# Performance work log

Hardware: AMD Instinct MI355X
Metric: run time of the kernel (lower is better)

Reference implementation:

```python
"""Two consecutive layers of a hybrid causal decoder trunk, run for a prompt group and a sample group that share all weights.

Layer 0 (even): RMSNorm -> one combined input projection whose columns feed two parallel head groups:
  A  gated DeltaNet: 4 heads, dk = dv = 128, width-4 causal depthwise conv + SiLU on q/k/v, L2-normalised q/k,
     per-head decay g = -exp(A_log) * softplus(a + dt_bias), per-head beta, delta rule
     S_t = exp(g_t) S_{t-1} + beta_t k_t (v_t - exp(g_t) S_{t-1}^T k_t)^T,  o_t = S_t^T q_t,
     per-head RMSNorm * silu(z) output gate; chunked WY form (prompt) / per-token recurrence (sample), identical math.
  B  RG-LRU: width 512, GeLU gate branch, width-4 causal depthwise conv, block-diagonal (8 blocks) gates,
     h_t = a_t h_{t-1} + sqrt(1 - a_t^2) (i_t x_t),  a_t = sigmoid(L)^(8 r_t), associative scan over positions.
  outputs concatenated (512 + 512) -> one output projection -> residual add.
Layer 1 (odd): RMSNorm -> sliding-window GQA (16 q heads, 4 kv heads, head dim 64): query t reads keys t-128..t,
  ALiBi bias -m_h (t - s), learned per-head sink logit in the softmax denominator -> output projection -> residual add.
Every layer: RMSNorm -> SwiGLU FFN (hidden 2816) -> residual add.  One final RMSNorm.

Inputs (NA = (DEPTH+1)//2 even layers, NC = DEPTH//2 odd layers, LB = min(128, PAST_LEN)):
  x_prompt (BATCH, SEQ, D_MODEL)          positions 0..SEQ-1
  x_sample (DEC_BATCH, DEC_SEQ, D_MODEL)  positions PAST_LEN..PAST_LEN+DEC_SEQ-1
  state_gdn      (NA, DEC_BATCH, 4, 128, 128)   gated DeltaNet matrix state
  state_gdn_conv (NA, DEC_BATCH, 3, 1536)       last 3 pre-conv q/k/v rows
  state_lru      (NA, DEC_BATCH, 512)           RG-LRU hidden state
  state_lru_conv (NA, DEC_BATCH, 3, 512)        last 3 pre-conv RG-LRU input rows
  cache_swa_k, cache_swa_v (NC, DEC_BATCH, LB, 4, 64)  last LB key / value rows of the window
  then the weights.
Output tuple (14 arrays):
  y_prompt (BATCH, SEQ, D_MODEL), y_sample (DEC_BATCH, DEC_SEQ, D_MODEL),
  prompt states: gdn (NA,BATCH,4,128,128), gdn_conv (NA,BATCH,3,1536), lru (NA,BATCH,512),
                 lru_conv (NA,BATCH,3,512), swa_k (NC,BATCH,128,4,64), swa_v (NC,BATCH,128,4,64),
  sample states: the same six arrays with DEC_BATCH in place of BATCH and LB window rows.
"""
import math
import jax
import jax.numpy as jnp
from jax import lax

D_MODEL = 1024
BATCH = 16
SEQ = 2048
DEPTH = 2
DEC_BATCH = 128
DEC_SEQ = 1
PAST_LEN = 16384

N_AB = (DEPTH + 1) // 2
N_C = DEPTH // 2

CONV_WIDTH = 4
GDN_HEADS = 4
GDN_DK = 128
GDN_DV = 128
GDN_CHUNK = 64
GDN_QK_W = GDN_HEADS * GDN_DK
GDN_QKV_W = 2 * GDN_QK_W + GDN_HEADS * GDN_DV
GDN_V_W = GDN_HEADS * GDN_DV
LRU_WIDTH = D_MODEL // 2
LRU_BLOCKS = 8
LRU_BW = LRU_WIDTH // LRU_BLOCKS
LRU_C = 8.0
AB_IN_W = GDN_QKV_W + GDN_V_W + 2 * GDN_HEADS + 2 * LRU_WIDTH
AB_MIX_W = GDN_V_W + LRU_WIDTH
SWA_HEADS = 16
SWA_KV_HEADS = 4
SWA_GROUP = SWA_HEADS // SWA_KV_HEADS
SWA_HEAD_DIM = 64
WINDOW = 128
SWA_KV_W = SWA_KV_HEADS * SWA_HEAD_DIM
SWA_OUT_W = SWA_HEADS * SWA_HEAD_DIM
SWA_QKV_W = SWA_OUT_W + 2 * SWA_KV_W
D_FF = -(-8 * D_MODEL // (3 * 256)) * 256
NORM_EPS = 1e-6


def rmsnorm(x, w):
    xf = x.astype(jnp.float32)
    y = xf * lax.rsqrt(jnp.mean(xf * xf, axis=-1, keepdims=True) + NORM_EPS)
    return (y * w.astype(jnp.float32)).astype(x.dtype)


def l2norm(x):
    return x * lax.rsqrt(jnp.sum(x * x, axis=-1, keepdims=True) + NORM_EPS)


def causal_conv(x, buf, w, b=None):
    xp = jnp.concatenate([buf.astype(x.dtype), x], axis=1)
    y = lax.conv_general_dilated(xp, w[:, None, :].astype(x.dtype), window_strides=(1,), padding='VALID',
                                 dimension_numbers=('NWC', 'WIO', 'NWC'), feature_group_count=x.shape[-1])
    if b is not None:
        y = y + b.astype(x.dtype)
    return y, xp[:, xp.shape[1] - (CONV_WIDTH - 1):]


def gdn_chunked(q, k, v, beta, g, s0):
    bsz, t, h, dk = q.shape
    dv = v.shape[-1]
    c = GDN_CHUNK
    n = t // c

    def blk(a):
        return jnp.moveaxis(a.reshape((bsz, n, c, h) + a.shape[3:]), 3, 1)

    q, k, v, beta, g = blk(q), blk(k), blk(v), blk(beta), blk(g)
    gam = jnp.cumsum(g, axis=-1)
    causal = jnp.tril(jnp.ones((c, c), dtype=bool))
    strict = jnp.tril(jnp.ones((c, c), dtype=bool), -1)
    decay = jnp.exp(jnp.where(causal, gam[..., :, None] - gam[..., None, :], -jnp.inf))
    kk = jnp.einsum('bhnid,bhnjd->bhnij', k, k)
    a_mat = jnp.where(strict, beta[..., None] * kk * decay, 0.0) + jnp.eye(c, dtype=q.dtype)
    rhs = jnp.concatenate([beta[..., None] * v, (beta * jnp.exp(gam))[..., None] * k], axis=-1)
    sol = lax.linalg.triangular_solve(a_mat, rhs, left_side=True, lower=True, unit_diagonal=True)
    w_val, w_key = sol[..., :dv], sol[..., dv:]
    qk = jnp.einsum('bhnid,bhnjd->bhnij', q, k) * decay
    q_dec = q * jnp.exp(gam)[..., None]
    k_tail = k * jnp.exp(gam[..., -1:] - gam)[..., None]
    g_tot = jnp.exp(gam[..., -1])

    def step(s, xs):
        wv, wk, qkn, qd, kt, gt = xs
        u = wv - jnp.einsum('bhcd,bhde->bhce', wk, s)
        o = jnp.einsum('bhcd,bhde->bhce', qd, s) + jnp.einsum('bhcj,bhje->bhce', qkn, u)
        s = s * gt[..., None, None] + jnp.einsum('bhcd,bhce->bhde', kt, u)
        return s, o

    xs = tuple(jnp.moveaxis(a, 2, 0) for a in (w_val, w_key, qk, q_dec, k_tail, g_tot))
    s_fin, o = lax.scan(step, s0, xs)
    o = jnp.transpose(o, (1, 0, 3, 2, 4)).reshape(bsz, t, h, dv)
    return o, s_fin


def gdn_stepwise(q, k, v, beta, g, s0):
    def step(s, xs):
        qt, kt, vt, bt, gt = xs
        s = s * jnp.exp(gt)[..., None, None]
        pred = jnp.einsum('bhd,bhde->bhe', kt, s)
        s = s + jnp.einsum('bhd,bhe->bhde', kt, bt[..., None] * (vt - pred))
        return s, jnp.einsum('bhd,bhde->bhe', qt, s)

    xs = tuple(jnp.swapaxes(a, 0, 1) for a in (q, k, v, beta, g))
    s_fin, o = lax.scan(step, s0, xs)
    return jnp.swapaxes(o, 0, 1), s_fin


def rglru(x, h0, wa, ba, wx, bx, lam):
    bsz, t, w = x.shape
    xb = x.reshape(bsz, t, LRU_BLOCKS, LRU_BW)
    r = jax.nn.sigmoid(jnp.einsum('btni,nij->btnj', xb, wa).reshape(bsz, t, w) + ba)
    i = jax.nn.sigmoid(jnp.einsum('btni,nij->btnj', xb, wx).reshape(bsz, t, w) + bx)
    log_a = -LRU_C * r * jax.nn.softplus(-lam)
    a = jnp.exp(log_a)
    b = jnp.sqrt(-jnp.expm1(2.0 * log_a)) * (i * x)

    def comb(lhs, rhs):
        return lhs[0] * rhs[0], rhs[0] * lhs[1] + rhs[1]

    a_cum, hs = lax.associative_scan(comb, (a, b), axis=1)
    hs = hs + a_cum * h0[:, None, :]
    return hs, hs[:, -1]


def mixer_ab(hn, w_in, conv_gdn_w, a_log, dt_bias, gdn_norm_w, conv_lru_w, conv_lru_b, lru_wa, lru_ba,
             lru_wx, lru_bx, lru_lambda, w_out, s0, gdn_buf, h0, lru_buf, chunked):
    f32 = jnp.float32
    bsz, t, _ = hn.shape
    c1 = GDN_QKV_W
    c2 = c1 + GDN_V_W
    c3 = c2 + GDN_HEADS
    c4 = c3 + GDN_HEADS
    c5 = c4 + LRU_WIDTH
    proj = hn @ w_in
    qkv, z, b_in, a_in, gate_in, xr_in = jnp.split(proj, [c1, c2, c3, c4, c5], axis=-1)
    qkv, gdn_buf_new = causal_conv(qkv, gdn_buf, conv_gdn_w)
    qkv = jax.nn.silu(qkv).astype(f32)
    q = l2norm(qkv[..., :GDN_QK_W].reshape(bsz, t, GDN_HEADS, GDN_DK)) * GDN_DK ** -0.5
    k = l2norm(qkv[..., GDN_QK_W:2 * GDN_QK_W].reshape(bsz, t, GDN_HEADS, GDN_DK))
    v = qkv[..., 2 * GDN_QK_W:].reshape(bsz, t, GDN_HEADS, GDN_DV)
    beta = jax.nn.sigmoid(b_in.astype(f32))
    g = -jnp.exp(a_log.astype(f32)) * jax.nn.softplus(a_in.astype(f32) + dt_bias.astype(f32))
    core = gdn_chunked if chunked else gdn_stepwise
    o, s_new = core(q, k, v, beta, g, s0.astype(f32))
    o = o * lax.rsqrt(jnp.mean(o * o, axis=-1, keepdims=True) + NORM_EPS) * gdn_norm_w.astype(f32)
    o = o * jax.nn.silu(z.astype(f32).reshape(bsz, t, GDN_HEADS, GDN_DV))
    o = o.reshape(bsz, t, GDN_V_W).astype(hn.dtype)
    xr, lru_buf_new = causal_conv(xr_in, lru_buf, conv_lru_w, conv_lru_b)
    hs, h_new = rglru(xr.astype(f32), h0.astype(f32), lru_wa.astype(f32), lru_ba.astype(f32),
                      lru_wx.astype(f32), lru_bx.astype(f32), lru_lambda.astype(f32))
    y_lru = jax.nn.gelu(gate_in) * hs.astype(hn.dtype)
    out = jnp.concatenate([o, y_lru], axis=-1) @ w_out
    return out, s_new.astype(hn.dtype), gdn_buf_new, h_new.astype(hn.dtype), lru_buf_new


def alibi_slopes():
    return jnp.exp2(-8.0 * jnp.arange(1, SWA_HEADS + 1, dtype=jnp.float32) / SWA_HEADS)


def window_attend(qg, kk, vv, rel, keep, sinks, slopes):
    f32 = jnp.float32
    s = jnp.einsum('bqhgd,bkhd->bhgqk', qg, kk).astype(f32) * SWA_HEAD_DIM ** -0.5
    s = s - slopes.reshape(SWA_KV_HEADS, SWA_GROUP, 1, 1) * rel.astype(f32)
    s = jnp.where(keep, s, -jnp.inf)
    sink = sinks.astype(f32).reshape(SWA_KV_HEADS, SWA_GROUP, 1, 1)
    m = jnp.maximum(jnp.max(s, axis=-1, keepdims=True), sink)
    p = jnp.exp(s - m)
    p = p / (jnp.sum(p, axis=-1, keepdims=True) + jnp.exp(sink - m))
    return jnp.einsum('bhgqk,bkhd->bqhgd', p.astype(vv.dtype), vv)


def mixer_c(hn, w_qkv, w_out, sinks, k_buf, v_buf):
    bsz, t, _ = hn.shape
    qkv = hn @ w_qkv
    q = qkv[..., :SWA_OUT_W].reshape(bsz, t, SWA_KV_HEADS, SWA_GROUP, SWA_HEAD_DIM)
    k = qkv[..., SWA_OUT_W:SWA_OUT_W + SWA_KV_W].reshape(bsz, t, SWA_KV_HEADS, SWA_HEAD_DIM)
    v = qkv[..., SWA_OUT_W + SWA_KV_W:].reshape(bsz, t, SWA_KV_HEADS, SWA_HEAD_DIM)
    slopes = alibi_slopes()
    if k_buf is None:
        nb = t // WINDOW
        qb = jnp.moveaxis(q.reshape(bsz, nb, WINDOW, SWA_KV_HEADS, SWA_GROUP, SWA_HEAD_DIM), 1, 0)

        def band(a):
            ab = jnp.moveaxis(a.reshape(bsz, nb, WINDOW, SWA_KV_HEADS, SWA_HEAD_DIM), 1, 0)
            prev = jnp.concatenate([jnp.zeros_like(ab[:1]), ab[:-1]], axis=0)
            return jnp.concatenate([prev, ab], axis=2)

        kb, vb = band(k), band(v)
        kj = jnp.arange(2 * WINDOW)[None, :]
        rel = jnp.arange(WINDOW)[:, None] + WINDOW - kj
        in_band = (rel >= 0) & (rel <= WINDOW)

        def one_block(args):
            qn, kn, vn, n = args
            keep = in_band & (n * WINDOW + kj - WINDOW >= 0)
            return window_attend(qn, kn, vn, rel, keep, sinks, slopes)

        o = lax.map(one_block, (qb, kb, vb, jnp.arange(nb)))
        o = jnp.moveaxis(o, 0, 1).reshape(bsz, t, SWA_OUT_W)
        k_new, v_new = k[:, t - WINDOW:], v[:, t - WINDOW:]
    else:
        lb = k_buf.shape[1]
        kk = jnp.concatenate([k_buf.astype(k.dtype), k], axis=1)
        vv = jnp.concatenate([v_buf.astype(v.dtype), v], axis=1)
        rel = (lb + jnp.arange(t))[:, None] - jnp.arange(lb + t)[None, :]
        keep = (rel >= 0) & (rel <= WINDOW)
        o = window_attend(q, kk, vv, rel, keep, sinks, slopes).reshape(bsz, t, SWA_OUT_W)
        k_new, v_new = kk[:, t:], vv[:, t:]
    return o @ w_out, k_new, v_new


def swiglu(hn, w_gate_up, w_down):
    gu = hn @ w_gate_up
    return (jax.nn.silu(gu[..., :D_FF]) * gu[..., D_FF:]) @ w_down


def run_trunk(x, gdn_s, gdn_cb, lru_h, lru_cb, swa_k, swa_v, prm, is_prompt):
    n_s, n_gcb, n_h, n_lcb, n_k, n_v = [], [], [], [], [], []
    ia = 0
    ic = 0
    for layer in range(DEPTH):
        hn = rmsnorm(x, prm['norm_mix'][layer])
        if layer % 2 == 0:
            out, s_new, gcb, h_new, lcb = mixer_ab(
                hn, prm['w_in_ab'][ia], prm['conv_gdn_w'][ia], prm['gdn_a_log'][ia], prm['gdn_dt_bias'][ia],
                prm['gdn_norm_w'][ia], prm['conv_lru_w'][ia], prm['conv_lru_b'][ia], prm['lru_wa'][ia],
                prm['lru_ba'][ia], prm['lru_wx'][ia], prm['lru_bx'][ia], prm['lru_lambda'][ia], prm['w_out_ab'][ia],
                gdn_s[ia], gdn_cb[ia], lru_h[ia], lru_cb[ia], is_prompt)
            n_s.append(s_new)
            n_gcb.append(gcb)
            n_h.append(h_new)
            n_lcb.append(lcb)
            ia += 1
        else:
            kb = None if is_prompt else swa_k[ic]
            vb = None if is_prompt else swa_v[ic]
            out, k_new, v_new = mixer_c(hn, prm['w_qkv_c'][ic], prm['w_out_c'][ic], prm['sinks_c'][ic], kb, vb)
            n_k.append(k_new)
            n_v.append(v_new)
            ic += 1
        x = x + out
        x = x + swiglu(rmsnorm(x, prm['norm_ffn'][layer]), prm['w_gate_up'][layer], prm['w_down'][layer])
    y = rmsnorm(x, prm['norm_final'])
    return (y, jnp.stack(n_s), jnp.stack(n_gcb), jnp.stack(n_h), jnp.stack(n_lcb),
            jnp.stack(n_k), jnp.stack(n_v))


def setup_inputs(seed: int = 0) -> dict:
    key = jax.random.key(seed)
    sub = jax.random.split(key, 32)
    idx = list(range(32))
    f32 = jnp.float32

    def nk():
        return sub[idx.pop()]

    def nrm(shape, scale):
        return jax.random.normal(nk(), shape, f32) * scale

    def gain(shape):
        return 1.0 + nrm(shape, 0.02)

    lb = min(WINDOW, PAST_LEN)
    dt = jnp.exp(jax.random.uniform(nk(), (N_AB, GDN_HEADS), f32, math.log(1e-3), math.log(1e-1)))
    a_pow = jax.random.uniform(nk(), (N_AB, LRU_WIDTH), f32, 0.9, 0.999)
    a_base = a_pow ** (1.0 / LRU_C)
    return {
        'x_prompt': nrm((BATCH, SEQ, D_MODEL), 1.0),
        'x_sample': nrm((DEC_BATCH, DEC_SEQ, D_MODEL), 1.0),
        'state_gdn': nrm((N_AB, DEC_BATCH, GDN_HEADS, GDN_DK, GDN_DV), 0.3),
        'state_gdn_conv': nrm((N_AB, DEC_BATCH, CONV_WIDTH - 1, GDN_QKV_W), 1.0),
        'state_lru': nrm((N_AB, DEC_BATCH, LRU_WIDTH), 0.5),
        'state_lru_conv': nrm((N_AB, DEC_BATCH, CONV_WIDTH - 1, LRU_WIDTH), 1.0),
        'cache_swa_k': nrm((N_C, DEC_BATCH, lb, SWA_KV_HEADS, SWA_HEAD_DIM), 1.0),
        'cache_swa_v': nrm((N_C, DEC_BATCH, lb, SWA_KV_HEADS, SWA_HEAD_DIM), 1.0),
        'norm_mix': gain((DEPTH, D_MODEL)),
        'norm_ffn': gain((DEPTH, D_MODEL)),
        'norm_final': gain((D_MODEL,)),
        'w_in_ab': nrm((N_AB, D_MODEL, AB_IN_W), D_MODEL ** -0.5),
        'conv_gdn_w': nrm((N_AB, CONV_WIDTH, GDN_QKV_W), CONV_WIDTH ** -0.5),
        'gdn_a_log': jnp.log(jax.random.uniform(nk(), (N_AB, GDN_HEADS), f32, 1.0, 16.0)),
        'gdn_dt_bias': dt + jnp.log(-jnp.expm1(-dt)),
        'gdn_norm_w': gain((N_AB, GDN_DV)),
        'conv_lru_w': nrm((N_AB, CONV_WIDTH, LRU_WIDTH), CONV_WIDTH ** -0.5),
        'conv_lru_b': nrm((N_AB, LRU_WIDTH), 0.02),
        'lru_wa': nrm((N_AB, LRU_BLOCKS, LRU_BW, LRU_BW), LRU_BW ** -0.5),
        'lru_ba': nrm((N_AB, LRU_WIDTH), 0.02),
        'lru_wx': nrm((N_AB, LRU_BLOCKS, LRU_BW, LRU_BW), LRU_BW ** -0.5),
        'lru_bx': nrm((N_AB, LRU_WIDTH), 0.02),
        'lru_lambda': jnp.log(a_base) - jnp.log1p(-a_base),
        'w_out_ab': nrm((N_AB, AB_MIX_W, D_MODEL), AB_MIX_W ** -0.5),
        'w_qkv_c': nrm((N_C, D_MODEL, SWA_QKV_W), D_MODEL ** -0.5),
        'w_out_c': nrm((N_C, SWA_OUT_W, D_MODEL), SWA_OUT_W ** -0.5),
        'sinks_c': nrm((N_C, SWA_HEADS), 1.0),
        'w_gate_up': nrm((DEPTH, D_MODEL, 2 * D_FF), D_MODEL ** -0.5),
        'w_down': nrm((DEPTH, D_FF, D_MODEL), D_FF ** -0.5),
    }


def reference(x_prompt, x_sample, state_gdn, state_gdn_conv, state_lru, state_lru_conv, cache_swa_k, cache_swa_v,
              norm_mix, norm_ffn, norm_final, w_in_ab, conv_gdn_w, gdn_a_log, gdn_dt_bias, gdn_norm_w,
              conv_lru_w, conv_lru_b, lru_wa, lru_ba, lru_wx, lru_bx, lru_lambda, w_out_ab, w_qkv_c, w_out_c,
              sinks_c, w_gate_up, w_down):
    prm = dict(norm_mix=norm_mix, norm_ffn=norm_ffn, norm_final=norm_final, w_in_ab=w_in_ab,
               conv_gdn_w=conv_gdn_w, gdn_a_log=gdn_a_log, gdn_dt_bias=gdn_dt_bias, gdn_norm_w=gdn_norm_w,
               conv_lru_w=conv_lru_w, conv_lru_b=conv_lru_b, lru_wa=lru_wa, lru_ba=lru_ba, lru_wx=lru_wx,
               lru_bx=lru_bx, lru_lambda=lru_lambda, w_out_ab=w_out_ab, w_qkv_c=w_qkv_c, w_out_c=w_out_c,
               sinks_c=sinks_c, w_gate_up=w_gate_up, w_down=w_down)
    bp = x_prompt.shape[0]
    dt = x_prompt.dtype
    z_s = jnp.zeros((N_AB, bp, GDN_HEADS, GDN_DK, GDN_DV), dt)
    z_gcb = jnp.zeros((N_AB, bp, CONV_WIDTH - 1, GDN_QKV_W), dt)
    z_h = jnp.zeros((N_AB, bp, LRU_WIDTH), dt)
    z_lcb = jnp.zeros((N_AB, bp, CONV_WIDTH - 1, LRU_WIDTH), dt)
    y_prompt, p_gdn, p_gdn_conv, p_lru, p_lru_conv, p_swa_k, p_swa_v = run_trunk(
        x_prompt, z_s, z_gcb, z_h, z_lcb, None, None, prm, True)
    y_sample, s_gdn, s_gdn_conv, s_lru, s_lru_conv, s_swa_k, s_swa_v = run_trunk(
        x_sample, state_gdn, state_gdn_conv, state_lru, state_lru_conv, cache_swa_k, cache_swa_v, prm, False)
    return (y_prompt, y_sample, p_gdn, p_gdn_conv, p_lru, p_lru_conv, p_swa_k, p_swa_v,
            s_gdn, s_gdn_conv, s_lru, s_lru_conv, s_swa_k, s_swa_v)
```

## Files before the change

kernel.hip:

```cpp
#include <hip/hip_runtime.h>
#include <cstdio>
#include <cstdint>

#define DI __device__ __forceinline__
#define LAS __attribute__((address_space(3)))
typedef unsigned short bf16_t;
typedef short bf16x8 __attribute__((ext_vector_type(8)));
typedef short bf16x4 __attribute__((ext_vector_type(4)));
typedef float f32x2 __attribute__((ext_vector_type(2)));
typedef float f32x4 __attribute__((ext_vector_type(4)));
typedef float f32x16 __attribute__((ext_vector_type(16)));
typedef unsigned u32x2 __attribute__((ext_vector_type(2)));
typedef unsigned u32x4 __attribute__((ext_vector_type(4)));
typedef __bf16 bf16v2 __attribute__((ext_vector_type(2)));

DI unsigned pk2(float a, float b) { bf16v2 v = {(__bf16)a, (__bf16)b}; return __builtin_bit_cast(unsigned, v); }
DI bf16_t f2bf(float a) { __bf16 v = (__bf16)a; return __builtin_bit_cast(bf16_t, v); }
DI float bf2f(unsigned h) { return __uint_as_float(h << 16); }
DI float bflo(unsigned w) { return __uint_as_float(w << 16); }
DI float bfhi(unsigned w) { return __uint_as_float(w & 0xffff0000u); }
DI float wave_sum(float v) {
#pragma unroll
    for (int o = 1; o < 64; o <<= 1) v += __shfl_xor(v, o);
    return v;
}
DI float sigmoidf_(float x) { return __builtin_amdgcn_rcpf(1.f + __expf(-x)); }
DI float siluf_(float x) { return x * __builtin_amdgcn_rcpf(1.f + __expf(-x)); }
DI float softplusf_(float x) { return fmaxf(x, 0.f) + log1pf(__expf(-fabsf(x))); }
DI float gelu_tanh(float x) { const float u = 0.7978845608028654f * (x + 0.044715f * x * x * x); return x * __builtin_amdgcn_rcpf(1.f + __expf(-2.0f * u)); }
#define BAR_LDS() do { asm volatile("s_waitcnt lgkmcnt(0)" ::: "memory"); __builtin_amdgcn_s_barrier(); asm volatile("" ::: "memory"); } while (0)

constexpr int D = 1024, TSEQ = 2048, NBATCH = 16, MP = NBATCH * TSEQ, NS = 128, MREAL = MP + NS, MPAD = 33024;
constexpr int NIN = 3072, FF = 2816, NGU = 2 * FF, NQKV = 1536;
constexpr float EPS = 1e-6f;
constexpr int NCHUNK = 32;
constexpr int NCHUNKS = NBATCH * 4 * NCHUNK;

constexpr size_t O_Y = 0;
constexpr size_t O_PGDN = (size_t)MREAL * D;
constexpr size_t O_PGDNCONV = O_PGDN + (size_t)16 * 4 * 128 * 128;
constexpr size_t O_PLRU = O_PGDNCONV + (size_t)16 * 3 * 1536;
constexpr size_t O_PLRUCONV = O_PLRU + (size_t)16 * 512;
constexpr size_t O_PSWAK = O_PLRUCONV + (size_t)16 * 3 * 512;
constexpr size_t O_PSWAV = O_PSWAK + (size_t)16 * 128 * 256;
constexpr size_t O_SGDN = O_PSWAV + (size_t)16 * 128 * 256;
constexpr size_t O_SGDNCONV = O_SGDN + (size_t)128 * 4 * 128 * 128;
constexpr size_t O_SLRU = O_SGDNCONV + (size_t)128 * 3 * 1536;
constexpr size_t O_SLRUCONV = O_SLRU + (size_t)128 * 512;
constexpr size_t O_SSWAK = O_SLRUCONV + (size_t)128 * 3 * 512;
constexpr size_t O_SSWAV = O_SSWAK + (size_t)128 * 128 * 256;
constexpr size_t O_END = O_SSWAV + (size_t)128 * 128 * 256;
static_assert(O_END == 53518336, "output size");

constexpr size_t MiB = 1u << 20;
constexpr size_t WS_CTL = 0, CTL_BYTES = 65536;
constexpr size_t WS_SS = 1 * MiB;
constexpr size_t SS_STRIDE = (size_t)MPAD * 4;
constexpr size_t WS_BA = 2 * MiB;
constexpr size_t WS_GT = WS_BA + (size_t)MPAD * 8 * 4;
constexpr size_t WS_W = 4 * MiB;
constexpr size_t W_IN = 0, W_OUTAB = W_IN + (size_t)NIN * D, W_GU0 = W_OUTAB + (size_t)D * D, W_GU1 = W_GU0 + (size_t)NGU * D,
                 W_DN0 = W_GU1 + (size_t)NGU * D, W_DN1 = W_DN0 + (size_t)D * FF, W_QKV = W_DN1 + (size_t)D * FF, W_OUTC = W_QKV + (size_t)NQKV * D,
                 W_END = W_OUTC + (size_t)D * D;
static_assert(W_END * 2 <= 50 * MiB, "weights");
constexpr size_t WS_BIG = 54 * MiB;
constexpr size_t BIG_BYTES = (size_t)MPAD * NIN * 2;
constexpr size_t WS_MIX = 250 * MiB;
constexpr size_t WS_XB = 316 * MiB;
constexpr size_t WS_GDNI = WS_XB;
constexpr size_t GDNI_STG = 57344;
constexpr size_t WS_GDNWV = WS_GDNI + (size_t)NCHUNKS * GDNI_STG;
constexpr size_t WS_ZS = WS_GDNWV + (size_t)NCHUNKS * 16384;
constexpr size_t WS_END = WS_ZS + (size_t)NCHUNKS * 16384;
static_assert(WS_BIG + BIG_BYTES <= WS_MIX && WS_MIX + (size_t)MPAD * D * 2 <= WS_XB && WS_END <= 492 * MiB, "ws map");

constexpr int LDS_MISC = 160 * 1024 - 256;
constexpr int LDS_BYTES = 160 * 1024;

#define XB_TMO      128
#define XB_XCNT(j)  (256  + 64 * (j))
#define XB_XSUB(j)  (1280 + 64 * (j))
#define XB_XGEN(j)  (2304 + 64 * (j))
#define XB_TOP      3328
#define XB_TOPGEN   3392
#define XCD_BAR_WORDS 3456
#define XB_SPIN_CAP (1u << 20)
DI unsigned xb_ld(unsigned* p)              { return __hip_atomic_load(p, __ATOMIC_RELAXED, __HIP_MEMORY_SCOPE_AGENT); }
DI unsigned xb_add(unsigned* p, unsigned v) { return __hip_atomic_fetch_add(p, v, __ATOMIC_RELAXED, __HIP_MEMORY_SCOPE_AGENT); }
DI unsigned xb_xcc_id() { return (unsigned)__builtin_amdgcn_s_getreg((3 << 11) | 20) & 0xFu; }
#define XB_SPIN(cond, bar) do { unsigned _sp = 0; while (cond) { __builtin_amdgcn_s_sleep(1); \
    if ((++_sp & 255u) == 0u) { if (xb_ld(&(bar)[XB_TMO])) break; if (_sp > XB_SPIN_CAP) { atomicAdd(&(bar)[XB_TMO], 1u); break; } } } } while (0)
struct XcdBarrier { unsigned* bar; unsigned x; volatile LAS unsigned* st; };
DI XcdBarrier xcd_barrier_post(unsigned* bar, volatile LAS unsigned* st) {
    XcdBarrier b; b.bar = bar; b.x = xb_xcc_id(); b.st = st;
    if (threadIdx.x == 0) (void)xb_add(&bar[XB_XCNT(b.x)], 1u);
    return b;
}
DI void xcd_barrier_complete(unsigned* bar, unsigned x, unsigned& nloc, unsigned& nx) {
    const unsigned G = gridDim.x;
    unsigned sum, cnt, mine, sp = 0u;
    for (;;) {
        sum = 0u; cnt = 0u; mine = 0u;
#pragma unroll
        for (unsigned j = 0; j < 16; ++j) { const unsigned c = xb_ld(&bar[XB_XCNT(j)]); sum += c; cnt += (c > 0u) ? 1u : 0u; mine = (j == x) ? c : mine; }
        if (sum == G) break;
        __builtin_amdgcn_s_sleep(1);
        if ((++sp & 255u) == 0u) { if (xb_ld(&bar[XB_TMO])) break; if (sp > XB_SPIN_CAP) { atomicAdd(&bar[XB_TMO], 1u); break; } }
    }
    nloc = mine > 0u ? mine : 1u; nx = cnt > 0u ? cnt : 1u;
}
DI void xcd_barrier(const XcdBarrier& b) {
    asm volatile("s_waitcnt vmcnt(0)" ::: "memory");
    __syncthreads();
    if (threadIdx.x == 0) {
        unsigned* bar = b.bar;
        __builtin_amdgcn_s_waitcnt(0);
        unsigned nloc = b.st[0], nx = b.st[1];
        if (nloc == 0u) { xcd_barrier_complete(bar, b.x, nloc, nx); b.st[0] = nloc; b.st[1] = nx; }
        const unsigned old = xb_add(&bar[XB_XSUB(b.x)], 1u);
        const unsigned gen = old / nloc;
        if (old + 1u == (gen + 1u) * nloc) {
            __builtin_amdgcn_fence(__ATOMIC_RELEASE, "agent");
            asm volatile("s_waitcnt vmcnt(0)" ::: "memory");
            const unsigned og = xb_add(&bar[XB_TOP], 1u);
            const unsigned tg = og / nx;
            if (og + 1u == (tg + 1u) * nx) xb_add(&bar[XB_TOPGEN], 1u);
            else XB_SPIN(xb_ld(&bar[XB_TOPGEN]) == tg, bar);
            __builtin_amdgcn_fence(__ATOMIC_ACQUIRE, "agent");
            xb_add(&bar[XB_XGEN(b.x)], 1u);
            asm volatile("s_waitcnt vmcnt(0)" ::: "memory");
        } else {
            XB_SPIN(xb_ld(&bar[XB_XGEN(b.x)]) == gen, bar);
            __builtin_amdgcn_fence(__ATOMIC_ACQUIRE, "agent");
            asm volatile("s_waitcnt vmcnt(0)" ::: "memory");
        }
    }
    __syncthreads();
}

struct Params { const float* in[29]; float* out; unsigned char* ws; int ph_lo, ph_hi; };
static_assert(sizeof(Params) == 29 * 8 + 16 + 8, "Params has no padding");
enum { I_XP = 0, I_XS, I_SGDN, I_SGDNCONV, I_SLRU, I_SLRUCONV, I_CK, I_CV, I_NMIX, I_NFFN, I_NFIN, I_WIN, I_CONVG, I_ALOG, I_DTB, I_GNW,
       I_CONVL, I_CONVLB, I_LWA, I_LBA, I_LWX, I_LBX, I_LLAM, I_WOUTAB, I_WQKV, I_WOUTC, I_SINKS, I_WGU, I_WDN };
#ifndef PG8_NT
#define PG8_NT 0
#endif
#if PG8_NT == 1
#define PG8_ST(p_, v_) __builtin_nontemporal_store((v_), (p_))
#else
#define PG8_ST(p_, v_) (*(p_) = (v_))
#endif
#if PG8_NT >= 1
#define PG8_STH(p_, v_) __builtin_nontemporal_store((v_), (p_))
#else
#define PG8_STH(p_, v_) (*(p_) = (v_))
#endif
#ifndef PG8_WGN
#define PG8_WGN 4
#endif
#ifndef PG8_BSTAT
#define PG8_BSTAT 1
#endif
#ifndef PG8_SP2
#define PG8_SP2 1
#endif
#ifndef PG8_ALIGN_EPI
#define PG8_ALIGN_EPI 1
#endif
namespace pg8 {
constexpr int BM = 256, BK = 64, HALF = 128, HTB = HALF * BK * 2, STAGE_BYTES = 8 * HTB, NXCD = 8, WGM = 8;
DI int lds_byte(int r, int c) { const int st = (r >> 4) * 2 + (c >> 5), rr = r & 15, cc = c & 31, ob = rr * 64 + cc * 2; return st * 1024 + (ob ^ (((ob >> 9) & 1) << 5)); }
DI void stage_rc(int b, int& R, int& C) { const int st = b / 1024, sb = b % 1024, swz = sb ^ (((sb >> 9) & 1) << 5); R = (st >> 1) * 16 + swz / 64; C = (st & 1) * 32 + (swz % 64) / 2; }
DI int perm32(int rho) { const int n = rho >> 4, i = rho & 15; return 8 * (i >> 2) + 4 * n + (i & 3); }
struct Unit { int pm, pn; };
struct Gemm { const bf16_t* A; const bf16_t* Bt; int M, N, K; };
struct StaticOrder {
    int nM, nN, nwg, G, c;
    DI void init(int M, int N, int G_, int c_) { nM = M / BM; nN = N / BM; nwg = nM * nN; G = G_; c = c_; }
    DI bool next(int i, Unit& u) const {
        const long L = (long)i * G + c; if (L >= nwg) return false;
        int wgid = (int)L; { const int q = nwg / NXCD, r = nwg % NXCD, xcd = wgid % NXCD, off = wgid / NXCD; wgid = (xcd < r ? xcd * (q + 1) : r * (q + 1) + (xcd - r) * q) + off; }
#if PG8_BSTAT
        const int nig = PG8_WGN * nM, gid = wgid / nig, fn = gid * PG8_WGN, gsz = (nN - fn) < PG8_WGN ? (nN - fn) : PG8_WGN;
        u.pn = fn + ((wgid % nig) % gsz); u.pm = (wgid % nig) / gsz; return true;
#else
        const int nig = WGM * nN, gid = wgid / nig, fm = gid * WGM, gsz = (nM - fm) < WGM ? (nM - fm) : WGM;
        u.pm = fm + ((wgid % nig) % gsz); u.pn = (wgid % nig) / gsz; return true;
#endif
    }
};

struct EpiScaleBf16 {
    static constexpr bool PERM = true;
    bf16_t* O; int ldc; const float* ss; int dry;
    DI void prefetch(float (&pre)[8], const Unit& u, int wr, int fr) const {
#pragma unroll
        for (int k = 0; k < 8; ++k) pre[k] = ss[u.pm * BM + wr * 64 + fr + (k >> 2) * HALF + (k & 3) * 16];
    }
    DI void operator()(const f32x4 (&acc)[2][2][4][2], const Unit& u, int wr, int wc, int fr, int fq, const float (&pre)[8]) const {
        const int row0 = u.pm * BM + wr * 64 + fr, col0 = u.pn * BM + wc * 32 + 8 * fq;
#pragma unroll
        for (int ai = 0; ai < 2; ++ai)
#pragma unroll
            for (int m = 0; m < 4; ++m) {
                const int r = row0 + ai * HALF + m * 16;
                const float rs = rsqrtf(pre[ai * 4 + m] * (1.0f / 1024.0f) + EPS);
                bf16_t* rowp = O + (size_t)r * ldc + col0;
#pragma unroll
                for (int bj = 0; bj < 2; ++bj) {
                    const f32x4 v0 = acc[ai][bj][m][0] * rs, v1 = acc[ai][bj][m][1] * rs;
                    u32x4 w; w.x = pk2(v0[0], v0[1]); w.y = pk2(v0[2], v0[3]); w.z = pk2(v1[0], v1[1]); w.w = pk2(v1[2], v1[3]);
                    if (!dry) PG8_ST((u32x4*)(rowp + bj * HALF), w); else if (w.x == 0x12345679u && w.y == 0x2468ace1u) *(u32x4*)(rowp + bj * HALF) = w;
                }
            }
    }
};
struct EpiSwiglu {
    static constexpr bool PERM = true;
    bf16_t* H; const float* ss;
    DI void prefetch(float (&pre)[8], const Unit& u, int wr, int fr) const {
#pragma unroll
        for (int k = 0; k < 8; ++k) pre[k] = ss[u.pm * BM + wr * 64 + fr + (k >> 2) * HALF + (k & 3) * 16];
    }
    DI void operator()(const f32x4 (&acc)[2][2][4][2], const Unit& u, int wr, int wc, int fr, int fq, const float (&pre)[8]) const {
        const int row0 = u.pm * BM + wr * 64 + fr, col0 = u.pn * HALF + wc * 32 + 8 * fq;
#pragma unroll
        for (int ai = 0; ai < 2; ++ai)
#pragma unroll
            for (int m = 0; m < 4; ++m) {
                const int r = row0 + ai * HALF + m * 16;
                const float rs = rsqrtf(pre[ai * 4 + m] * (1.0f / 1024.0f) + EPS), rs2 = rs * rs, rsl = -1.4426950408889634f * rs;
                float hv[8];
#pragma unroll
                for (int n = 0; n < 2; ++n)
#pragma unroll
                    for (int j = 0; j < 4; ++j) { const float a0 = acc[ai][0][m][n][j];
                        hv[4 * n + j] = (a0 * acc[ai][1][m][n][j]) * rs2 * __builtin_amdgcn_rcpf(1.f + __builtin_amdgcn_exp2f(a0 * rsl)); }
                u32x4 w; w.x = pk2(hv[0], hv[1]); w.y = pk2(hv[2], hv[3]); w.z = pk2(hv[4], hv[5]); w.w = pk2(hv[6], hv[7]);
                PG8_STH((u32x4*)(H + (size_t)r * FF + col0), w);
            }
    }
};
struct EpiResidual {
    static constexpr bool PERM = true;
    const bf16_t* base; bf16_t* XB; float* ss; int dry; LAS unsigned char* lds;
    DI void prefetch(float (&pre)[8], const Unit&, int, int) const {
#pragma unroll
        for (int k = 0; k < 8; ++k) pre[k] = 0.f;
    }
    DI void operator()(const f32x4 (&acc)[2][2][4][2], const Unit& u, int wr, int wc, int fr, int fq, const float (&)[8]) const {
        const int col0 = u.pn * BM + wc * 32 + 8 * fq;
        float qv[8];
#pragma unroll
        for (int ai = 0; ai < 2; ++ai) {
            u32x4 bv[4][2];
#pragma unroll
            for (int m = 0; m < 4; ++m) { const bf16_t* bp = base + (size_t)(u.pm * BM + ai * HALF + wr * 64 + m * 16 + fr) * D + col0;
#pragma unroll
                for (int bj = 0; bj < 2; ++bj) bv[m][bj] = *(const u32x4*)(bp + bj * HALF); }
#pragma unroll
            for (int m = 0; m < 4; ++m) {
                const int r = u.pm * BM + ai * HALF + wr * 64 + m * 16 + fr;
                float q = 0.f;
#pragma unroll
                for (int bj = 0; bj < 2; ++bj) {
                    const u32x4 b4 = bv[m][bj];
                    const f32x4 o0 = (f32x4){bflo(b4.x), bfhi(b4.x), bflo(b4.y), bfhi(b4.y)} + acc[ai][bj][m][0];
                    const f32x4 o1 = (f32x4){bflo(b4.z), bfhi(b4.z), bflo(b4.w), bfhi(b4.w)} + acc[ai][bj][m][1];
                    u32x4 w; w.x = pk2(o0[0], o0[1]); w.y = pk2(o0[2], o0[3]); w.z = pk2(o1[0], o1[1]); w.w = pk2(o1[2], o1[3]);
                    if (dry != 1) PG8_ST((u32x4*)(XB + (size_t)r * D + col0 + bj * HALF), w);
                    q += ((o0[0] * o0[0] + o0[1] * o0[1]) + (o0[2] * o0[2] + o0[3] * o0[3])) + ((o1[0] * o1[0] + o1[1] * o1[1]) + (o1[2] * o1[2] + o1[3] * o1[3]));
                }
                qv[ai * 4 + m] = q;
            }
            asm volatile("" ::: "memory");
        }
#pragma unroll
        for (int k = 0; k < 8; ++k) qv[k] += __shfl_xor(qv[k], 16);
#pragma unroll
        for (int k = 0; k < 8; ++k) qv[k] += __shfl_xor(qv[k], 32);
        LAS float* part = (LAS float*)(lds + STAGE_BYTES);
        if (fq == 0) {
#pragma unroll
            for (int k = 0; k < 8; ++k) part[wc * 256 + (k >> 2) * HALF + wr * 64 + (k & 3) * 16 + fr] = qv[k];
        }
        asm volatile("s_waitcnt lgkmcnt(0)" ::: "memory");
        __builtin_amdgcn_s_barrier();
        if (wr == 0 && dry != 1) { const int row = wc * 64 + fq * 16 + fr;
            atomicAdd(ss + u.pm * BM + row, (part[row] + part[256 + row]) + (part[512 + row] + part[768 + row])); }
    }
};

struct EpiResidualFinal {
    static constexpr bool PERM = true;
    const bf16_t* base; float* Y; const float* w; unsigned long long* slots; LAS unsigned char* lds;
    DI void prefetch(float (&pre)[8], const Unit&, int, int) const {
#pragma unroll
        for (int k = 0; k < 8; ++k) pre[k] = 0.f;
    }
    DI void operator()(f32x4 (&acc)[2][2][4][2], const Unit& u, int wr, int wc, int fr, int fq, const float (&)[8]) const {
        const int col0 = u.pn * BM + wc * 32 + 8 * fq;
        float qv[8];
#pragma unroll
        for (int ai = 0; ai < 2; ++ai) {
            u32x4 bv[4][2];
#pragma unroll
            for (int m = 0; m < 4; ++m) { const bf16_t* bp = base + (size_t)(u.pm * BM + ai * HALF + wr * 64 + m * 16 + fr) * D + col0;
#pragma unroll
                for (int bj = 0; bj < 2; ++bj) bv[m][bj] = *(const u32x4*)(bp + bj * HALF); }
#pragma unroll
            for (int m = 0; m < 4; ++m) {
                float q = 0.f;
#pragma unroll
                for (int bj = 0; bj < 2; ++bj) {
                    const u32x4 b4 = bv[m][bj];
                    const f32x4 o0 = (f32x4){bflo(b4.x), bfhi(b4.x), bflo(b4.y), bfhi(b4.y)} + acc[ai][bj][m][0];
                    const f32x4 o1 = (f32x4){bflo(b4.z), bfhi(b4.z), bflo(b4.w), bfhi(b4.w)} + acc[ai][bj][m][1];
                    acc[ai][bj][m][0] = o0; acc[ai][bj][m][1] = o1;
                    q += ((o0[0] * o0[0] + o0[1] * o0[1]) + (o0[2] * o0[2] + o0[3] * o0[3])) + ((o1[0] * o1[0] + o1[1] * o1[1]) + (o1[2] * o1[2] + o1[3] * o1[3]));
                }
                qv[ai * 4 + m] = q;
            }
            asm volatile("" ::: "memory");
        }
#pragma unroll
        for (int k = 0; k < 8; ++k) qv[k] += __shfl_xor(qv[k], 16);
#pragma unroll
        for (int k = 0; k < 8; ++k) qv[k] += __shfl_xor(qv[k], 32);
        LAS float* part = (LAS float*)(lds + STAGE_BYTES);
        LAS float* rsrow = part + 1024;
        if (fq == 0) {
#pragma unroll
            for (int k = 0; k < 8; ++k) part[wc * 256 + (k >> 2) * HALF + wr * 64 + (k & 3) * 16 + fr] = qv[k];
        }
        asm volatile("s_waitcnt lgkmcnt(0)" ::: "memory");
        __builtin_amdgcn_s_barrier();
        if (wr == 0) {
            const int row = wc * 64 + fq * 16 + fr;
            const float s = (part[row] + part[256 + row]) + (part[512 + row] + part[768 + row]);
            unsigned long long* sl = slots + (size_t)u.pm * 1024 + row;
            __hip_atomic_store(sl + u.pn * 256, ((unsigned long long)__float_as_uint(s) << 32) | 1ull, __ATOMIC_RELAXED, __HIP_MEMORY_SCOPE_AGENT);
            float tot = s;
#pragma unroll
            for (int j = 1; j < 4; ++j) {
                unsigned long long* p = sl + ((u.pn + j) & 3) * 256;
                unsigned long long v = __hip_atomic_load(p, __ATOMIC_RELAXED, __HIP_MEMORY_SCOPE_AGENT);
                for (unsigned sp = 0; (unsigned)v != 1u && sp < (1u << 22); ++sp) { __builtin_amdgcn_s_sleep(1); v = __hip_atomic_load(p, __ATOMIC_RELAXED, __HIP_MEMORY_SCOPE_AGENT); }
                tot += __uint_as_float((unsigned)(v >> 32));
            }
            rsrow[row] = rsqrtf(tot * (1.0f / 1024.0f) + EPS);
        }
        asm volatile("s_waitcnt lgkmcnt(0)" ::: "memory");
        __builtin_amdgcn_s_barrier();
        f32x4 wv[2][2];
#pragma unroll
        for (int bj = 0; bj < 2; ++bj) { wv[bj][0] = *(const f32x4*)(w + col0 + bj * HALF); wv[bj][1] = *(const f32x4*)(w + col0 + bj * HALF + 4); }
#pragma unroll
        for (int ai = 0; ai < 2; ++ai)
#pragma unroll
            for (int m = 0; m < 4; ++m) {
                const int rl = ai * HALF + wr * 64 + m * 16 + fr;
                const float rs = rsrow[rl];
                float* yp = Y + (size_t)(u.pm * BM + rl) * D + col0;
#pragma unroll
                for (int bj = 0; bj < 2; ++bj) {
                    PG8_ST((f32x4*)(yp + bj * HALF), acc[ai][bj][m][0] * rs * wv[bj][0]);
                    PG8_ST((f32x4*)(yp + bj * HALF + 4), acc[ai][bj][m][1] * rs * wv[bj][1]);
                }
            }
    }
};

enum { TAIL_SCALE = 0, TAIL_SWIGLU = 1, TAIL_RES = 2 };
struct TailArgs { const bf16_t* A; const bf16_t* Bt; int K; int N;
                  bf16_t* O; int ldo; const float* ss_in;
                  const bf16_t* base; bf16_t* XB; float* ss_out;
                  int cp_phase; const f32x4* cp_src[2]; f32x4* cp_dst[2]; };
template <int MODE>
DI void gemm_tail(const TailArgs& t, int G) {
    int tid = threadIdx.x; asm volatile("" : "+v"(tid));
    const int lane = tid & 63, wave = __builtin_amdgcn_readfirstlane(tid >> 6), fr = lane & 15, fq = lane >> 4;
    const int NT = t.N / 16, nitems = 8 * NT, K = t.K;
    for (int it = wave * G + (int)blockIdx.x; it < nitems; it += 8 * G) {
        const int mt = it & 7, nt = it >> 3;
        const bf16_t* ap = t.A + (size_t)(MP + 16 * mt + fr) * K + 8 * fq;
        int brow;
        if (MODE == TAIL_SWIGLU) brow = (nt >> 3) * 256 + (nt & 7) * 16 + fr; else brow = 16 * nt + fr;
        const bf16_t* bp = t.Bt + (size_t)brow * K + 8 * fq;
        f32x4 acc0 = (f32x4){0.f, 0.f, 0.f, 0.f}, acc1 = acc0;
        constexpr int KS = (MODE == TAIL_SWIGLU) ? 4 : 8, KB = 32 * KS;
        bf16x8 av[2][KS], bv[2][KS], cv[2][KS];
#define TL_LOAD(buf, kk) do { _Pragma("unroll") for (int ks = 0; ks < KS; ++ks) { av[buf][ks] = *(const bf16x8*)(ap + (kk) + 32 * ks); bv[buf][ks] = *(const bf16x8*)(bp + (kk) + 32 * ks); \
            if (MODE == TAIL_SWIGLU) cv[buf][ks] = *(const bf16x8*)(bp + (size_t)128 * K + (kk) + 32 * ks); } } while (0)
#define TL_MMA(buf) do { _Pragma("unroll") for (int ks = 0; ks < KS; ++ks) { acc0 = __builtin_amdgcn_mfma_f32_16x16x32_bf16(bv[buf][ks], av[buf][ks], acc0, 0, 0, 0); \
            if (MODE == TAIL_SWIGLU) acc1 = __builtin_amdgcn_mfma_f32_16x16x32_bf16(cv[buf][ks], av[buf][ks], acc1, 0, 0, 0); } } while (0)
#define TL_SB __builtin_amdgcn_sched_barrier(0)
        TL_LOAD(0, 0);
        int k0 = 0;
        for (; k0 + 2 * KB <= K; k0 += 2 * KB) { TL_SB; TL_LOAD(1, k0 + KB); TL_SB; TL_MMA(0); TL_SB; if (k0 + 2 * KB < K) TL_LOAD(0, k0 + 2 * KB); TL_SB; TL_MMA(1); }
        TL_SB;
        if (k0 < K) TL_MMA(0);
#undef TL_SB
#undef TL_LOAD
#undef TL_MMA
        const int m = 16 * mt + fr, c = 16 * nt + 4 * fq;
        if (MODE == TAIL_SCALE) {
            const float rs = rsqrtf(t.ss_in[MP + m] * (1.0f / 1024.0f) + EPS);
            *(u32x2*)(t.O + (size_t)(MP + m) * t.ldo + c) = (u32x2){pk2(acc0[0] * rs, acc0[1] * rs), pk2(acc0[2] * rs, acc0[3] * rs)};
        } else if (MODE == TAIL_SWIGLU) {
            const float rs = rsqrtf(t.ss_in[MP + m] * (1.0f / 1024.0f) + EPS);
            float hv[4];
#pragma unroll
            for (int j = 0; j < 4; ++j) { const float g = acc0[j] * rs, up = acc1[j] * rs; hv[j] = g * __builtin_amdgcn_rcpf(1.f + __expf(-g)) * up; }
            *(u32x2*)(t.O + (size_t)(MP + m) * t.ldo + c) = (u32x2){pk2(hv[0], hv[1]), pk2(hv[2], hv[3])};
        } else {
            const u32x2 b2 = *(const u32x2*)(t.base + (size_t)(MP + m) * D + c);
            const f32x4 o = (f32x4){bflo(b2.x), bfhi(b2.x), bflo(b2.y), bfhi(b2.y)} + acc0;
            *(u32x2*)(t.XB + (size_t)(MP + m) * D + c) = (u32x2){pk2(o[0], o[1]), pk2(o[2], o[3])};
            float q = (o[0] * o[0] + o[1] * o[1]) + (o[2] * o[2] + o[3] * o[3]);
            q += __shfl_xor(q, 16); q += __shfl_xor(q, 32);
            if (fq == 0) atomicAdd(t.ss_out + MP + m, q);
        }
    }
    if (MODE == TAIL_RES && t.cp_phase >= 0) {
        const int widx = wave * G + (int)blockIdx.x, nidle = 8 * G - nitems;
        if (widx >= nitems && nidle > 0) {
            const int total = 2 * 128 * 8128, nsl = 4 * nidle, sl = t.cp_phase * nidle + (widx - nitems);
            const int per = (total + nsl - 1) / nsl, p0 = sl * per, p1 = (p0 + per < total) ? p0 + per : total;
            for (int pc = p0 + lane; pc < p1; pc += 64) { const int tsel = pc >= 128 * 8128, off = pc - tsel * 128 * 8128, smp = off / 8128, w = off - smp * 8128;
                (tsel ? t.cp_dst[1] : t.cp_dst[0])[smp * 8192 + w] = (tsel ? t.cp_src[1] : t.cp_src[0])[smp * 8192 + 64 + w]; }
        }
    }
}

DI void gemm_tail_res(const TailArgs& t, int G, LAS unsigned char* lds) {
    int tid = threadIdx.x; asm volatile("" : "+v"(tid));
    const int lane = tid & 63, wave = __builtin_amdgcn_readfirstlane(tid >> 6), fr = lane & 15, fq = lane >> 4;
    const int K = t.K, ntiles = 8 * (t.N / 16), nch = K >> 8, half = wave >> 2, split = wave & 3;
    LAS f32x4* red = (LAS f32x4*)lds;
    for (int pair = (int)blockIdx.x; 2 * pair < ntiles; pair += G) {
        const int tile = 2 * pair + half, mt = tile & 7, nt = tile >> 3;
        const bf16_t* ap = t.A + (size_t)(MP + 16 * mt + fr) * K + 8 * fq;
        const bf16_t* bp = t.Bt + (size_t)(16 * nt + fr) * K + 8 * fq;
        f32x4 acc0 = (f32x4){0.f, 0.f, 0.f, 0.f};
        bf16x8 av[2][8], bv[2][8];
#define TR_LOAD(buf, kk) do { _Pragma("unroll") for (int ks = 0; ks < 8; ++ks) { av[buf][ks] = *(const bf16x8*)(ap + (kk) + 32 * ks); bv[buf][ks] = *(const bf16x8*)(bp + (kk) + 32 * ks); } } while (0)
#define TR_MMA(buf) do { _Pragma("unroll") for (int ks = 0; ks < 8; ++ks) acc0 = __builtin_amdgcn_mfma_f32_16x16x32_bf16(bv[buf][ks], av[buf][ks], acc0, 0, 0, 0); } while (0)
        int c = split;
        if (c < nch) TR_LOAD(0, c * 256);
        while (c < nch) {
            __builtin_amdgcn_sched_barrier(0);
            if (c + 4 < nch) TR_LOAD(1, (c + 4) * 256);
            __builtin_amdgcn_sched_barrier(0);
            TR_MMA(0);
            c += 4; if (c >= nch) break;
            __builtin_amdgcn_sched_barrier(0);
            if (c + 4 < nch) TR_LOAD(0, (c + 4) * 256);
            __builtin_amdgcn_sched_barrier(0);
            TR_MMA(1);
            c += 4;
        }
#undef TR_LOAD
#undef TR_MMA
        if (split > 0) red[(half * 3 + split - 1) * 64 + lane] = acc0;
        __syncthreads();
        if (split == 0) {
            acc0 += (red[(half * 3 + 0) * 64 + lane] + red[(half * 3 + 1) * 64 + lane]) + red[(half * 3 + 2) * 64 + lane];
            const int m = 16 * mt + fr, cc = 16 * nt + 4 * fq;
            const u32x2 b2 = *(const u32x2*)(t.base + (size_t)(MP + m) * D + cc);
            const f32x4 o = (f32x4){bflo(b2.x), bfhi(b2.x), bflo(b2.y), bfhi(b2.y)} + acc0;
            *(u32x2*)(t.XB + (size_t)(MP + m) * D + cc) = (u32x2){pk2(o[0], o[1]), pk2(o[2], o[3])};
            float q = (o[0] * o[0] + o[1] * o[1]) + (o[2] * o[2] + o[3] * o[3]);
            q += __shfl_xor(q, 16); q += __shfl_xor(q, 32);
            if (fq == 0) atomicAdd(t.ss_out + MP + m, q);
        }
        if (2 * (pair + G) < ntiles) __syncthreads();
    }
    if (t.cp_phase >= 0 && split > 0) {
        const int nw = 6 * G, widx = (int)blockIdx.x * 6 + half * 3 + (split - 1);
        const int total = 2 * 128 * 8128, nsl = 4 * nw, sl = t.cp_phase * nw + widx;
        const int per = (total + nsl - 1) / nsl, p0 = sl * per, p1 = (p0 + per < total) ? p0 + per : total;
        for (int pb = p0 + lane; pb < p1; pb += 6 * 64) {
            f32x4 tmp[6];
#pragma unroll
            for (int j = 0; j < 6; ++j) { const int pc = pb + 64 * j; if (pc < p1) { const int tsel = pc >= 128 * 8128, off = pc - tsel * 128 * 8128, smp = off / 8128, w = off - smp * 8128;
                tmp[j] = (tsel ? t.cp_src[1] : t.cp_src[0])[smp * 8192 + 64 + w]; } }
            __builtin_amdgcn_sched_barrier(0);
#pragma unroll
            for (int j = 0; j < 6; ++j) { const int pc = pb + 64 * j; if (pc < p1) { const int tsel = pc >= 128 * 8128, off = pc - tsel * 128 * 8128, smp = off / 8128, w = off - smp * 8128;
                (tsel ? t.cp_dst[1] : t.cp_dst[0])[smp * 8192 + w] = tmp[j]; } }
        }
    }
    __syncthreads();
}

template <class Epi>
DI void gemm_phase(LAS unsigned char* lds, const Gemm g, const StaticOrder& S, const Epi& E) {
    const int tid = threadIdx.x, wid = __builtin_amdgcn_readfirstlane(tid >> 6), lane = tid & 63, wr = wid >> 2, wc = wid & 3, fr = lane & 15, fq = lane >> 4;
    const int K = g.K, nt = K / BK;
    unsigned voffA[2], voffB[2];
#pragma unroll
    for (int i = 0; i < 2; ++i) { int R, C; stage_rc(tid * 16 + i * 8192, R, C); const int Rb = Epi::PERM ? ((R & ~31) + perm32(R & 31)) : R;
        voffA[i] = (unsigned)(R * K + C) * 2u; voffB[i] = (unsigned)(Rb * K + C) * 2u; }
    const size_t kstep = (size_t)(BK * 2);
    const size_t hstep = (size_t)HALF * K * 2;
    const size_t tstep = 2 * hstep;
    const unsigned ldsw = (unsigned)wid * 1024u;
    const int aoff = lds_byte(wr * 64 + fr, fq * 8), boff = lds_byte(wc * 32 + fr, fq * 8);
#define PG8_SA(b, h) (((b) * 2 + (h)) * HTB)
#define PG8_SB(b, h) ((4 + (b) * 2 + (h)) * HTB)
#define PG8_STAGE(bufoff, gbase, voff) do { _Pragma("unroll") for (int _i = 0; _i < 2; ++_i) \
        __builtin_amdgcn_global_load_lds((const unsigned*)((const char*)(gbase) + (voff)[_i]), (LAS unsigned*)(lds + (bufoff) + ldsw + _i * 8192), 16, 0, 0); } while (0)
#define PG8_LDA(dst, b, h) do { _Pragma("unroll") for (int m = 0; m < 4; ++m) _Pragma("unroll") for (int k = 0; k < 2; ++k) dst[m][k] = *(const LAS bf16x8*)(lds + PG8_SA(b, h) + aoff + m * 2048 + k * 1024); } while (0)
#define PG8_LDB(dst, b, h) do { _Pragma("unroll") for (int n = 0; n < 2; ++n) _Pragma("unroll") for (int k = 0; k < 2; ++k) dst[n][k] = *(const LAS bf16x8*)(lds + PG8_SB(b, h) + boff + n * 2048 + k * 1024); } while (0)
#define PG8_MMA(ai, bj, At, Bt) do { __builtin_amdgcn_s_setprio(1); _Pragma("unroll") for (int m = 0; m < 4; ++m) _Pragma("unroll") for (int n = 0; n < 2; ++n) _Pragma("unroll") for (int k = 0; k < 2; ++k) \
        acc[ai][bj][m][n] = __builtin_amdgcn_mfma_f32_16x16x32_bf16(Bt[n][k], At[m][k], acc[ai][bj][m][n], 0, 0, 0); __builtin_amdgcn_s_setprio(0); } while (0)
#define PG8_WAIT_V(n) asm volatile("s_waitcnt vmcnt(" #n ")" ::: "memory")
#define PG8_WAIT_L(n) asm volatile("s_waitcnt lgkmcnt(" #n ")" ::: "memory")
#define PG8_BAR __builtin_amdgcn_s_barrier()
#define PG8_SCHED __builtin_amdgcn_sched_barrier(0)
    Unit cur, nxt; int ui = 0;
    if (!S.next(0, cur)) return;
    f32x4 acc[2][2][4][2];
#pragma unroll
    for (int a = 0; a < 2; ++a)
#pragma unroll
        for (int b = 0; b < 2; ++b)
#pragma unroll
            for (int m = 0; m < 4; ++m)
#pragma unroll
                for (int n = 0; n < 2; ++n) acc[a][b][m][n] = (f32x4){0.f, 0.f, 0.f, 0.f};
    bf16x8 At[4][2], B0[2][2], B1[2][2];
    float pre[8];
    const char* cA = (const char*)g.A + (size_t)cur.pm * tstep; const char* cB = (const char*)g.Bt + (size_t)cur.pn * tstep;
    if (PG8_SP2) {
        PG8_STAGE(PG8_SB(0, 0), cB, voffB); PG8_STAGE(PG8_SB(0, 1), cB + hstep, voffB); PG8_STAGE(PG8_SA(0, 0), cA, voffA); PG8_STAGE(PG8_SA(0, 1), cA + hstep, voffA);
        if (wr == 1) PG8_BAR;
        PG8_WAIT_V(2); PG8_BAR;
        PG8_STAGE(PG8_SB(1, 0), cB + kstep, voffB); PG8_STAGE(PG8_SA(1, 0), cA + kstep, voffA); PG8_STAGE(PG8_SB(1, 1), cB + hstep + kstep, voffB);
        PG8_WAIT_V(6); PG8_BAR;
    } else {
    PG8_STAGE(PG8_SB(0, 0), cB, voffB); PG8_STAGE(PG8_SA(0, 0), cA, voffA); PG8_STAGE(PG8_SB(0, 1), cB + hstep, voffB); PG8_STAGE(PG8_SA(0, 1), cA + hstep, voffA);
    if (wr == 1) PG8_BAR;
    PG8_WAIT_V(4); PG8_BAR;
    PG8_STAGE(PG8_SB(1, 0), cB + kstep, voffB); PG8_STAGE(PG8_SA(1, 0), cA + kstep, voffA); PG8_STAGE(PG8_SB(1, 1), cB + hstep + kstep, voffB);
    PG8_WAIT_V(6); PG8_BAR;
    }
    for (;;) {
        const bool has_next = S.next(ui + 1, nxt);
        const char* nA = has_next ? (const char*)g.A + (size_t)nxt.pm * tstep : cA; const char* nB = has_next ? (const char*)g.Bt + (size_t)nxt.pn * tstep : cB;
        for (int t = 0; t < nt; t += 2) {
            const bool last = (t == nt - 2);
            const char* a1 = cA + (size_t)(t + 1) * kstep;
            const char* a2 = last ? nA : cA + (size_t)(t + 2) * kstep; const char* b2 = last ? nB : cB + (size_t)(t + 2) * kstep;
            const char* a3 = a2 + kstep; const char* b3 = b2 + kstep;
            if (last) E.prefetch(pre, cur, wr, fr);
            if (PG8_SP2) {
            PG8_LDB(B0, 0, 0); PG8_LDB(B1, 0, 1); PG8_SCHED; PG8_LDA(At, 0, 0); PG8_STAGE(PG8_SA(1, 1), a1 + hstep, voffA);
            PG8_WAIT_V(8); PG8_WAIT_L(0); PG8_BAR; PG8_MMA(0, 0, At, B0); PG8_MMA(0, 1, At, B1); PG8_BAR; PG8_SCHED;
            PG8_LDA(At, 0, 1); PG8_STAGE(PG8_SB(0, 0), b2, voffB); PG8_STAGE(PG8_SB(0, 1), b2 + hstep, voffB); PG8_STAGE(PG8_SA(0, 0), a2, voffA);
            PG8_WAIT_V(8); PG8_WAIT_L(0); PG8_BAR; PG8_MMA(1, 0, At, B0); PG8_MMA(1, 1, At, B1); PG8_BAR; PG8_SCHED;
            PG8_LDB(B0, 1, 0); PG8_LDB(B1, 1, 1); PG8_SCHED; PG8_LDA(At, 1, 0); PG8_STAGE(PG8_SA(0, 1), a2 + hstep, voffA);
            PG8_WAIT_V(8); PG8_WAIT_L(0); PG8_BAR; PG8_MMA(0, 0, At, B0); PG8_MMA(0, 1, At, B1); PG8_BAR; PG8_SCHED;
            PG8_LDA(At, 1, 1); PG8_STAGE(PG8_SB(1, 0), b3, voffB); PG8_STAGE(PG8_SB(1, 1), b3 + hstep, voffB); PG8_STAGE(PG8_SA(1, 0), a3, voffA);
            PG8_WAIT_V(8); PG8_WAIT_L(0); PG8_BAR; PG8_MMA(1, 0, At, B0); PG8_MMA(1, 1, At, B1); PG8_BAR; PG8_SCHED;
            } else {
            PG8_LDB(B0, 0, 0); PG8_SCHED; PG8_LDA(At, 0, 0); PG8_STAGE(PG8_SA(1, 1), a1 + hstep, voffA);
            PG8_WAIT_L(8); PG8_BAR; PG8_WAIT_L(0); PG8_MMA(0, 0, At, B0); PG8_BAR; PG8_SCHED;
            PG8_LDB(B1, 0, 1); PG8_STAGE(PG8_SB(0, 0), b2, voffB);
            PG8_BAR; PG8_WAIT_L(0); PG8_MMA(0, 1, At, B1); PG8_BAR;
            PG8_LDA(At, 0, 1); PG8_STAGE(PG8_SA(0, 0), a2, voffA);
            PG8_BAR; PG8_WAIT_L(0); PG8_MMA(1, 0, At, B0); PG8_BAR; PG8_SCHED;
            PG8_STAGE(PG8_SB(0, 1), b2 + hstep, voffB);
            PG8_WAIT_V(6); PG8_BAR; PG8_MMA(1, 1, At, B1); PG8_BAR;
            PG8_LDB(B0, 1, 0); PG8_SCHED; PG8_LDA(At, 1, 0); PG8_STAGE(PG8_SA(0, 1), a2 + hstep, voffA);
            PG8_WAIT_L(8); PG8_BAR; PG8_WAIT_L(0); PG8_MMA(0, 0, At, B0); PG8_BAR; PG8_SCHED;
            PG8_LDB(B1, 1, 1); PG8_STAGE(PG8_SB(1, 0), b3, voffB);
            PG8_BAR; PG8_WAIT_L(0); PG8_MMA(0, 1, At, B1); PG8_BAR;
            PG8_LDA(At, 1, 1); PG8_STAGE(PG8_SA(1, 0), a3, voffA);
            PG8_BAR; PG8_WAIT_L(0); PG8_MMA(1, 0, At, B0); PG8_BAR; PG8_SCHED;
            PG8_STAGE(PG8_SB(1, 1), b3 + hstep, voffB);
            PG8_WAIT_V(6); PG8_BAR; PG8_MMA(1, 1, At, B1); PG8_BAR;
            }
        }
        if (PG8_ALIGN_EPI) { if (wr == 0) PG8_BAR; }
        E(acc, cur, wr, wc, fr, fq, pre);
        if (!has_next) break;
#pragma unroll
        for (int a = 0; a < 2; ++a)
#pragma unroll
            for (int b = 0; b < 2; ++b)
#pragma unroll
                for (int m = 0; m < 4; ++m)
#pragma unroll
                    for (int n = 0; n < 2; ++n) acc[a][b][m][n] = (f32x4){0.f, 0.f, 0.f, 0.f};
        cur = nxt; cA = nA; cB = nB; ++ui;
        if (PG8_ALIGN_EPI) { if (wr == 1) PG8_BAR; }
    }
    PG8_WAIT_V(0);
    if (!PG8_ALIGN_EPI) { if (wr == 0) PG8_BAR; }
    PG8_BAR;
#undef PG8_SA
#undef PG8_SB
#undef PG8_STAGE
#undef PG8_LDA
#undef PG8_LDB
#undef PG8_MMA
#undef PG8_WAIT_V
#undef PG8_WAIT_L
#undef PG8_BAR
#undef PG8_SCHED
}
}
struct TrJob { const float* W; int ldw; int K; const float* sc; bf16_t* WT; int nblk32; int kind; };
DI int tr_src_col(int kind, int d0) {
    if (kind == 1) return d0 < 2048 ? d0 : d0 + 8;
    if (kind == 2) { const int pn = d0 >> 8, c0 = d0 & 255; return c0 < 128 ? pn * 128 + c0 : FF + pn * 128 + (c0 - 128); }
    return d0;
}
struct TrItem { const float* src; const float* sc; bf16_t* dst; int ldw; int K; };
DI void p0_tr_decode(const TrJob (&J)[8], const int (&cnt)[8], int it, TrItem& T) {
    int r = it; T.src = nullptr;
#pragma unroll
    for (int j = 0; j < 8; ++j) {
        if (r >= 0 && r < cnt[j]) { const int nb64 = J[j].nblk32 >> 1, kb = r / nb64, nb = r % nb64, k0 = 64 * kb, d0 = 64 * nb, n0 = tr_src_col(J[j].kind, d0);
            T.src = J[j].W + (size_t)k0 * J[j].ldw + n0; T.sc = J[j].sc ? J[j].sc + k0 : nullptr; T.dst = J[j].WT + (size_t)d0 * J[j].K + k0; T.ldw = J[j].ldw; T.K = J[j].K; r = -1; }
        else if (r >= 0) r -= cnt[j];
    }
}
#define P0_TR_LOAD(V, T) do { _Pragma("unroll") for (int i = 0; i < 16; ++i) V[i] = *(const f32x4*)((T).src + (size_t)(4 * i + (lane >> 4)) * (T).ldw + 4 * (lane & 15)); } while (0)
DI void p0_tr_finish(const f32x4 (&V)[16], const TrItem& T, LAS float* scr, int lane) {
#pragma unroll
    for (int i = 0; i < 16; ++i) { const int kk = 4 * i + (lane >> 4); f32x4 v = V[i]; if (T.sc) v = v * T.sc[kk];
        LAS float* d = scr + kk * 65 + 4 * (lane & 15); d[0] = v[0]; d[1] = v[1]; d[2] = v[2]; d[3] = v[3]; }
    asm volatile("s_waitcnt lgkmcnt(0)" ::: "memory");
    const int c = lane & 7;
#pragma unroll
    for (int j = 0; j < 8; ++j) { const int n = (lane >> 3) + 8 * j; const LAS float* s = scr + (8 * c) * 65 + n;
        u32x4 o; o.x = pk2(s[0 * 65], s[1 * 65]); o.y = pk2(s[2 * 65], s[3 * 65]); o.z = pk2(s[4 * 65], s[5 * 65]); o.w = pk2(s[6 * 65], s[7 * 65]);
        *(u32x4*)(T.dst + (size_t)n * T.K + 8 * c) = o; }
    asm volatile("s_waitcnt lgkmcnt(0)" ::: "memory");
}
DI void p0_prologue(const Params& P, LAS unsigned char* lds, int vcu, int G) {
    int tid = threadIdx.x; asm volatile("" : "+v"(tid)); const int lane = tid & 63, wave = __builtin_amdgcn_readfirstlane(tid >> 6);
    LAS float* scr = (LAS float*)(lds + wave * 16896);
    const int gw = vcu * 8 + wave, NGW = G * 8;
    bf16_t* Wb = (bf16_t*)(P.ws + WS_W);
    {
        int cnt[8]; TrJob J[8];
        J[0] = TrJob{P.in[I_WIN], 3080, D, P.in[I_NMIX], Wb + W_IN, NIN / 32, 1};
        J[1] = TrJob{P.in[I_WOUTAB], D, D, nullptr, Wb + W_OUTAB, D / 32, 0};
        J[2] = TrJob{P.in[I_WGU], NGU, D, P.in[I_NFFN], Wb + W_GU0, NGU / 32, 2};
        J[3] = TrJob{P.in[I_WGU] + (size_t)D * NGU, NGU, D, P.in[I_NFFN] + D, Wb + W_GU1, NGU / 32, 2};
        J[4] = TrJob{P.in[I_WDN], D, FF, nullptr, Wb + W_DN0, D / 32, 0};
        J[5] = TrJob{P.in[I_WDN] + (size_t)FF * D, D, FF, nullptr, Wb + W_DN1, D / 32, 0};
        J[6] = TrJob{P.in[I_WQKV], NQKV, D, P.in[I_NMIX] + D, Wb + W_QKV, NQKV / 32, 0};
        J[7] = TrJob{P.in[I_WOUTC], D, D, nullptr, Wb + W_OUTC, D / 32, 0};
        int total = 0;
#pragma unroll
        for (int j = 0; j < 8; ++j) { cnt[j] = (J[j].nblk32 >> 1) * (J[j].K / 64); total += cnt[j]; }
        f32x4 VA[16], VB[16]; TrItem TA, TB;
        int it = gw;
        if (it < total) { p0_tr_decode(J, cnt, it, TA); P0_TR_LOAD(VA, TA); }
        while (it < total) {
            const int itb = it + NGW;
            if (itb < total) { p0_tr_decode(J, cnt, itb, TB); P0_TR_LOAD(VB, TB); }
            p0_tr_finish(VA, TA, scr, lane);
            const int ita = itb + NGW;
            if (ita < total) { p0_tr_decode(J, cnt, ita, TA); P0_TR_LOAD(VA, TA); }
            if (itb < total) p0_tr_finish(VB, TB, scr, lane);
            it = ita;
        }
    }
    {
        bf16_t* XB = (bf16_t*)P.out; float* ss0 = (float*)(P.ws + WS_SS); float* BA = (float*)(P.ws + WS_BA);
        const float* nm = P.in[I_NMIX]; const float* win = P.in[I_WIN];
        float wq[4][4][8];
#pragma unroll
        for (int j = 0; j < 4; ++j)
#pragma unroll
            for (int e = 0; e < 4; ++e) { const int k = 256 * j + 4 * lane + e; const float gk = nm[k];
                const f32x4 a = *(const f32x4*)(win + (size_t)k * 3080 + 2048), b = *(const f32x4*)(win + (size_t)k * 3080 + 2052);
                wq[j][e][0] = a[0] * gk; wq[j][e][1] = a[1] * gk; wq[j][e][2] = a[2] * gk; wq[j][e][3] = a[3] * gk;
                wq[j][e][4] = b[0] * gk; wq[j][e][5] = b[1] * gk; wq[j][e][6] = b[2] * gk; wq[j][e][7] = b[3] * gk; }
        f32x4 vn[4];
#define P0_ROW_LOAD(m_) do { const float* xr_ = ((m_) < MP) ? P.in[I_XP] + (size_t)(m_) * D : P.in[I_XS] + (size_t)((m_) - MP) * D; \
            _Pragma("unroll") for (int j = 0; j < 4; ++j) vn[j] = *((const f32x4*)xr_ + 64 * j + lane); } while (0)
        if (gw < MREAL) P0_ROW_LOAD(gw);
        for (int m = gw; m < MREAL; m += NGW) {
            f32x4 v[4]; float s = 0.f; float dacc[8];
#pragma unroll
            for (int j = 0; j < 4; ++j) v[j] = vn[j];
            if (m + NGW < MREAL) P0_ROW_LOAD(m + NGW);
#pragma unroll
            for (int c = 0; c < 8; ++c) dacc[c] = 0.f;
#pragma unroll
            for (int j = 0; j < 4; ++j) { s += (v[j][0] * v[j][0] + v[j][1] * v[j][1]) + (v[j][2] * v[j][2] + v[j][3] * v[j][3]);
#pragma unroll
                for (int e = 0; e < 4; ++e)
#pragma unroll
                    for (int c = 0; c < 8; ++c) dacc[c] += v[j][e] * wq[j][e][c]; }
            s = wave_sum(s);
#pragma unroll
            for (int c = 0; c < 8; ++c) dacc[c] = wave_sum(dacc[c]);
            const float rs = rsqrtf(s * (1.0f / 1024.0f) + EPS);
            u32x2* o8 = (u32x2*)(XB + (size_t)m * D) + lane;
#pragma unroll
            for (int j = 0; j < 4; ++j) { u32x2 w; w.x = pk2(v[j][0], v[j][1]); w.y = pk2(v[j][2], v[j][3]); o8[64 * j] = w; }
            if (lane == 0) { ss0[m] = s; *(f32x4*)(BA + (size_t)m * 8) = (f32x4){dacc[0] * rs, dacc[1] * rs, dacc[2] * rs, dacc[3] * rs}; *(f32x4*)(BA + (size_t)m * 8 + 4) = (f32x4){dacc[4] * rs, dacc[5] * rs, dacc[6] * rs, dacc[7] * rs}; }
        }
#undef P0_ROW_LOAD
        float* ssz = (float*)(P.ws + WS_SS);
        for (int i = vcu * 512 + tid; i < 4 * MPAD; i += G * 512) ssz[MPAD + i] = 0.f;
        for (int i = vcu * 512 + tid; i < MPAD - MREAL; i += G * 512) ssz[MREAL + i] = 0.f;
    }
}
DI int swapb(int t) { return (t & ~12) | ((t & 4) << 1) | ((t & 8) >> 1); }
DI int img256(int row, int chunk) { return row * 256 + ((chunk ^ (row & 15)) << 4); }
DI int img128(int row, int chunk) { const int L = row >> 1, slot = ((row & 1) << 3) | chunk; return L * 256 + ((slot ^ (L & 15)) << 4); }

constexpr int GP_QF = 0, GP_AM = 0, GP_QKM = 17408, GP_KF = 33792, GP_VF = 67584, GP_QB = 101376, GP_KB = 118784, GP_SM = 136192, GP_AB = 137728, GP_TB = 146944;
constexpr int GDNI_WK = 0, GDNI_QD = 16384, GDNI_KT = 32768, GDNI_QK = 49152;

template <int MODE>
DI void gdn_prep_phase(const Params& P, LAS unsigned char* lds, int bx, int G) {
    int tid0 = threadIdx.x; asm volatile("" : "+v"(tid0)); const int wave = __builtin_amdgcn_readfirstlane(tid0 >> 6);
    int tid = tid0; int lane = tid & 63;
    const bf16_t* proj = (const bf16_t*)(P.ws + WS_BIG);
    LAS float* SSQ = (LAS float*)(lds + GP_SM); LAS float* SSK = SSQ + 64; LAS float* BETA = SSQ + 128; LAS float* GAM = SSQ + 192; LAS float* EG = SSQ + 256;
    if (bx >= NCHUNKS) return;
    int g48 = tid % 48, seg = tid / 48, which = g48 >> 4, cg = g48 & 15;
    u32x4 raw[11]; float bav = 0.f, aav = 0.f;
#define GP_LOAD(ci_) do { const int n_ = (ci_) & 31, h_ = ((ci_) >> 5) & 3, b_ = (ci_) >> 7, R0_ = b_ * TSEQ + n_ * 64; \
        if (tid < 384) { const int col_ = which * 512 + h_ * 128 + 8 * cg; \
            _Pragma("unroll") for (int j = 0; j < 11; ++j) { const int t = seg * 8 - 3 + j; raw[j] = (u32x4){0u, 0u, 0u, 0u}; \
                if (n_ > 0 || t >= 0) raw[j] = *(const u32x4*)(proj + (size_t)(R0_ + t) * NIN + col_); } } \
        else if (wave == 6) { const float* BA_ = (const float*)(P.ws + WS_BA) + (size_t)(R0_ + lane) * 8; bav = BA_[h_]; aav = BA_[4 + h_]; } } while (0)
    GP_LOAD(bx);
  for (int ci = bx; ci < NCHUNKS; ci += G) {
    tid = tid0; asm volatile("" : "+v"(tid));
    lane = tid & 63; g48 = tid % 48; seg = tid / 48; which = g48 >> 4; cg = g48 & 15;
    const int n = ci & 31, h = (ci >> 5) & 3, b = ci >> 7;
    const int R0 = b * TSEQ + n * 64;
    unsigned char* gout = MODE ? P.ws + 494 * MiB + (size_t)(ci & 127) * GDNI_STG : P.ws + WS_GDNI + (size_t)ci * GDNI_STG;
    BAR_LDS();
    if (tid >= 448) { const int t = tid - 448; SSQ[t] = 0.f; SSK[t] = 0.f; }
    const u32x4* zsrc = (const u32x4*)(proj + (size_t)(R0 + (tid >> 3)) * NIN + 1536 + h * 128 + 16 * (tid & 7));
    const u32x4 zr0 = zsrc[0], zr1 = zsrc[1];
    f32x4 cw[4][2];
    if (tid < 384) { const int col = which * 512 + h * 128 + 8 * cg;
#pragma unroll
        for (int j = 0; j < 4; ++j) { cw[j][0] = *(const f32x4*)(P.in[I_CONVG] + j * 1536 + col); cw[j][1] = *(const f32x4*)(P.in[I_CONVG] + j * 1536 + col + 4); } }
    BAR_LDS();
    if (tid < 384 && !(MODE & 2)) {
#pragma unroll
        for (int tt = 0; tt < 8; ++tt) {
            float y[8];
#pragma unroll
            for (int e = 0; e < 8; ++e) y[e] = 0.f;
#pragma unroll
            for (int j = 0; j < 4; ++j) { const u32x4 w = raw[tt + j];
                y[0] += cw[j][0][0] * bflo(w.x); y[1] += cw[j][0][1] * bfhi(w.x); y[2] += cw[j][0][2] * bflo(w.y); y[3] += cw[j][0][3] * bfhi(w.y);
                y[4] += cw[j][1][0] * bflo(w.z); y[5] += cw[j][1][1] * bfhi(w.z); y[6] += cw[j][1][2] * bflo(w.w); y[7] += cw[j][1][3] * bfhi(w.w); }
            float q = 0.f;
#pragma unroll
            for (int e = 0; e < 8; ++e) { y[e] = siluf_(y[e]); q += y[e] * y[e]; }
            const int t = seg * 8 + tt;
            LAS float* dst = (LAS float*)(lds + (which == 0 ? GP_QF : (which == 1 ? GP_KF : GP_VF))) + t * 132 + 8 * cg;
            *(LAS f32x4*)dst = (f32x4){y[0], y[1], y[2], y[3]}; *(LAS f32x4*)(dst + 4) = (f32x4){y[4], y[5], y[6], y[7]};
            if (which == 0) atomicAdd((float*)(SSQ + t), q); else if (which == 1) atomicAdd((float*)(SSK + t), q);
        }
    } else if (wave == 6) {
        const int t = lane;
        const float beta = sigmoidf_(bav);
        const float g = -__expf(P.in[I_ALOG][h]) * softplusf_(aav + P.in[I_DTB][h]);
        float c = g;
#pragma unroll
        for (int o = 1; o < 64; o <<= 1) { const float tv = __shfl_up(c, o); if (lane >= o) c += tv; }
        BETA[t] = beta; GAM[t] = c; EG[t] = __expf(c);
        if (lane == 63 && MODE == 0) ((float*)(P.ws + WS_GT))[ci] = __expf(c);
    }
    if (ci + G < NCHUNKS) GP_LOAD(ci + G);
    BAR_LDS();
    if (!(MODE & 32))
#pragma unroll
    for (int rep = 0; rep < 4; ++rep) {
        const int idx = tid + 512 * (rep & 1), i = idx >> 4, sh = idx & 15, s = sh >> 1, hh = sh & 1, d0 = 16 * s + 4 * hh, d1 = d0 + 8;
        if (rep < 2) {
            LAS float* qf = (LAS float*)(lds + GP_QF) + i * 132;
            const float rn = rsqrtf(SSQ[i] + EPS) * 0.08838834764831845f;
            const f32x4 a = *(LAS f32x4*)(qf + d0) * rn, c = *(LAS f32x4*)(qf + d1) * rn;
            LAS bf16_t* qb = (LAS bf16_t*)(lds + GP_QB) + i * 136;
            *(LAS u32x2*)(qb + d0) = (u32x2){pk2(a[0], a[1]), pk2(a[2], a[3])}; *(LAS u32x2*)(qb + d1) = (u32x2){pk2(c[0], c[1]), pk2(c[2], c[3])};
            const float eg = EG[i]; const f32x4 ae = a * eg, ce = c * eg;
            *(u32x4*)(gout + GDNI_QD + img256(i, 2 * s + hh)) = (u32x4){pk2(ae[0], ae[1]), pk2(ae[2], ae[3]), pk2(ce[0], ce[1]), pk2(ce[2], ce[3])};
        } else {
            LAS float* kf = (LAS float*)(lds + GP_KF) + i * 132;
            const float rn = rsqrtf(SSK[i] + EPS);
            const f32x4 a = *(LAS f32x4*)(kf + d0) * rn, c = *(LAS f32x4*)(kf + d1) * rn;
            *(LAS f32x4*)(kf + d0) = a; *(LAS f32x4*)(kf + d1) = c;
            LAS bf16_t* kb = (LAS bf16_t*)(lds + GP_KB) + i * 136;
            *(LAS u32x2*)(kb + d0) = (u32x2){pk2(a[0], a[1]), pk2(a[2], a[3])}; *(LAS u32x2*)(kb + d1) = (u32x2){pk2(c[0], c[1]), pk2(c[2], c[3])};
        }
    }
    BAR_LDS();
    if (!(MODE & 4)) {
        const int sel = wave >> 2, mt = wave & 3, fr = lane & 15, fq = lane >> 4;
        const LAS unsigned char* abase = lds + (sel ? GP_QB : GP_KB) + (16 * mt + fr) * 272 + fq * 16;
        bf16x8 af[4];
#pragma unroll
        for (int ks = 0; ks < 4; ++ks) af[ks] = *(const LAS bf16x8*)(abase + ks * 64);
        f32x4 acc[4];
#pragma unroll
        for (int nt = 0; nt < 4; ++nt) { acc[nt] = (f32x4){0.f, 0.f, 0.f, 0.f};
            const LAS unsigned char* bbase = lds + GP_KB + (16 * nt + fr) * 272 + fq * 16;
#pragma unroll
            for (int ks = 0; ks < 4; ++ks) { const bf16x8 bfv = *(const LAS bf16x8*)(bbase + ks * 64); acc[nt] = __builtin_amdgcn_mfma_f32_16x16x32_bf16(af[ks], bfv, acc[nt], 0, 0, 0); } }
#pragma unroll
        for (int nt = 0; nt < 4; ++nt) { const int j = 16 * nt + fr; const float gj = GAM[j];
#pragma unroll
            for (int r = 0; r < 4; ++r) { const int i = 16 * mt + 4 * fq + r; const float dec = __expf(GAM[i] - gj);
                if (sel == 0) { const float a = (j < i) ? BETA[i] * acc[nt][r] * dec : 0.f;
                    if (nt == mt) ((LAS float*)(lds + GP_AM))[i * 68 + j] = a;
                    *((LAS bf16_t*)(lds + GP_AB) + i * 72 + j) = f2bf(-a); }
                else ((LAS float*)(lds + GP_QKM))[i * 64 + j] = (j <= i) ? acc[nt][r] * dec : 0.f; } }
    }
    BAR_LDS();
    if (wave == 7) {
        const int bb = lane >> 4, c = lane & 15;
        const LAS float* ab = (const LAS float*)(lds + GP_AM) + (16 * bb) * 68 + 16 * bb;
        float t[16];
#pragma unroll
        for (int i = 0; i < 16; ++i) {
            float s = (i == c) ? 1.f : 0.f;
#pragma unroll
            for (int j = 0; j < i; ++j) s -= ab[i * 68 + j] * t[j];
            t[i] = s;
        }
#pragma unroll
        for (int i = 0; i < 16; ++i) *((LAS bf16_t*)(lds + GP_TB) + (bb * 16 + i) * 16 + c) = f2bf(t[i]);
    } else if (!(MODE & 8)) {
        const float glast = GAM[63];
        for (int idx = tid; idx < 1024; idx += 448) {
            const int dk = idx & 127, chunk = idx >> 7, s = chunk >> 1, hh = chunk & 1;
            float v[8];
#pragma unroll
            for (int j = 0; j < 8; ++j) { const int i = 16 * s + 8 * (j >> 2) + 4 * hh + (j & 3); v[j] = ((const LAS float*)(lds + GP_KF))[i * 132 + dk] * __expf(glast - GAM[i]); }
            *(u32x4*)(gout + GDNI_KT + img128(dk, chunk)) = (u32x4){pk2(v[0], v[1]), pk2(v[2], v[3]), pk2(v[4], v[5]), pk2(v[6], v[7])};
        }
        for (int idx = tid; idx < 512; idx += 448) {
            const int i = idx >> 3, chunk = idx & 7, s = chunk >> 1, hh = chunk & 1, j0 = 16 * s + 4 * hh;
            const LAS float* qm = (const LAS float*)(lds + GP_QKM) + i * 64;
            const f32x4 a = *(const LAS f32x4*)(qm + j0), c = *(const LAS f32x4*)(qm + j0 + 8);
            *(u32x4*)(gout + GDNI_QK + img128(i, chunk)) = (u32x4){pk2(a[0], a[1]), pk2(a[2], a[3]), pk2(c[0], c[1]), pk2(c[2], c[3])};
        }
    }
    BAR_LDS();
    if (!(MODE & 1)) {
        const int fr = lane & 15, q = lane >> 4;
        f32x4 R[4][2]; unsigned Xp[4][2][2];
#pragma unroll
        for (int bk = 0; bk < 4; ++bk)
#pragma unroll
            for (int r = 0; r < 4; ++r) { const int i = 16 * bk + 4 * q + r; float bi = BETA[i]; if (wave >= 4) bi *= EG[i];
#pragma unroll
                for (int nt = 0; nt < 2; ++nt) { const int c = 32 * (wave & 3) + 16 * nt + fr;
                    R[bk][nt][r] = bi * ((const LAS float*)(lds + (wave < 4 ? GP_VF : GP_KF)))[i * 132 + c]; } }
        const u32x2 zz = (u32x2){0u, 0u};
#define RD_AB(row, col) (*(const LAS u32x2*)((const LAS bf16_t*)(lds + GP_AB) + (row) * 72 + (col)))
#define MK8(lo, hi) __builtin_bit_cast(bf16x8, (u32x4){(lo).x, (lo).y, (hi).x, (hi).y})
#pragma unroll
        for (int bk = 0; bk < 4; ++bk) {
            if (bk == 1) { const bf16x8 af = MK8(RD_AB(16 + fr, 4 * q), zz);
#pragma unroll
                for (int nt = 0; nt < 2; ++nt) { const u32x2 x0 = (u32x2){Xp[0][nt][0], Xp[0][nt][1]}; R[1][nt] = __builtin_amdgcn_mfma_f32_16x16x32_bf16(af, MK8(x0, zz), R[1][nt], 0, 0, 0); } }
            if (bk == 2) { const bf16x8 af = MK8(RD_AB(32 + fr, 4 * q), RD_AB(32 + fr, 16 + 4 * q));
#pragma unroll
                for (int nt = 0; nt < 2; ++nt) { const u32x2 x0 = (u32x2){Xp[0][nt][0], Xp[0][nt][1]}, x1 = (u32x2){Xp[1][nt][0], Xp[1][nt][1]};
                    R[2][nt] = __builtin_amdgcn_mfma_f32_16x16x32_bf16(af, MK8(x0, x1), R[2][nt], 0, 0, 0); } }
            if (bk == 3) { const bf16x8 af = MK8(RD_AB(48 + fr, 4 * q), RD_AB(48 + fr, 16 + 4 * q)), ag = MK8(RD_AB(48 + fr, 32 + 4 * q), zz);
#pragma unroll
                for (int nt = 0; nt < 2; ++nt) { const u32x2 x0 = (u32x2){Xp[0][nt][0], Xp[0][nt][1]}, x1 = (u32x2){Xp[1][nt][0], Xp[1][nt][1]}, x2 = (u32x2){Xp[2][nt][0], Xp[2][nt][1]};
                    R[3][nt] = __builtin_amdgcn_mfma_f32_16x16x32_bf16(af, MK8(x0, x1), R[3][nt], 0, 0, 0);
                    R[3][nt] = __builtin_amdgcn_mfma_f32_16x16x32_bf16(ag, MK8(x2, zz), R[3][nt], 0, 0, 0); } }
            const bf16x8 tf = MK8(*(const LAS u32x2*)((const LAS bf16_t*)(lds + GP_TB) + (bk * 16 + fr) * 16 + 4 * q), zz);
#pragma unroll
            for (int nt = 0; nt < 2; ++nt) {
                const u32x2 rp = (u32x2){pk2(R[bk][nt][0], R[bk][nt][1]), pk2(R[bk][nt][2], R[bk][nt][3])};
                R[bk][nt] = __builtin_amdgcn_mfma_f32_16x16x32_bf16(tf, MK8(rp, zz), (f32x4){0.f, 0.f, 0.f, 0.f}, 0, 0, 0);
                Xp[bk][nt][0] = pk2(R[bk][nt][0], R[bk][nt][1]); Xp[bk][nt][1] = pk2(R[bk][nt][2], R[bk][nt][3]);
            }
        }
#undef RD_AB
#undef MK8
        if (wave < 4) {
            unsigned char* wv = MODE ? P.ws + 502 * MiB + (size_t)(ci & 127) * 16384 : P.ws + WS_GDNWV + (size_t)ci * 16384;
#pragma unroll
            for (int bk = 0; bk < 4; ++bk)
#pragma unroll
                for (int nt = 0; nt < 2; ++nt)
                    *(u32x2*)(wv + ((((wave * 2 + (bk >> 1)) * 64 + (q & 1) * 32 + 16 * nt + fr) << 5) + (8 * (bk & 1) + 4 * (q >> 1)) * 2)) = (u32x2){Xp[bk][nt][0], Xp[bk][nt][1]};
        } else if (!(MODE & 16)) {
#pragma unroll
            for (int nt = 0; nt < 2; ++nt) { const int d = 32 * (wave - 4) + 16 * nt + fr, pos = swapb(d);
#pragma unroll
                for (int bk = 0; bk < 4; ++bk)
#pragma unroll
                    for (int r = 0; r < 4; ++r) { const int i = 16 * bk + 4 * q + r;
                        *(bf16_t*)(gout + GDNI_WK + img256(i, pos >> 3) + (pos & 7) * 2) = f2bf(-R[bk][nt][r]); } }
        }
    }
    {
        const float* nwp = P.in[I_GNW] + 16 * (tid & 7);
        const f32x4 n0 = *(const f32x4*)nwp, n1 = *(const f32x4*)(nwp + 4), n2 = *(const f32x4*)(nwp + 8), n3 = *(const f32x4*)(nwp + 12);
        u32x4 o0, o1;
        o0.x = pk2(siluf_(bflo(zr0.x)) * n0[0], siluf_(bfhi(zr0.x)) * n0[1]); o0.y = pk2(siluf_(bflo(zr0.y)) * n0[2], siluf_(bfhi(zr0.y)) * n0[3]);
        o0.z = pk2(siluf_(bflo(zr0.z)) * n1[0], siluf_(bfhi(zr0.z)) * n1[1]); o0.w = pk2(siluf_(bflo(zr0.w)) * n1[2], siluf_(bfhi(zr0.w)) * n1[3]);
        o1.x = pk2(siluf_(bflo(zr1.x)) * n2[0], siluf_(bfhi(zr1.x)) * n2[1]); o1.y = pk2(siluf_(bflo(zr1.y)) * n2[2], siluf_(bfhi(zr1.y)) * n2[3]);
        o1.z = pk2(siluf_(bflo(zr1.z)) * n3[0], siluf_(bfhi(zr1.z)) * n3[1]); o1.w = pk2(siluf_(bflo(zr1.w)) * n3[2], siluf_(bfhi(zr1.w)) * n3[3]);
        u32x4* zd = (u32x4*)((MODE ? P.ws + 504 * MiB + (size_t)(ci & 127) * 16384 : P.ws + WS_ZS + (size_t)ci * 16384) + (size_t)(tid >> 3) * 256 + 32 * (tid & 7));
        zd[0] = o0; zd[1] = o1;
    }
  }
#undef GP_LOAD
}
DI bf16x8 pack_acc(const f32x16& x, int s) {
    u32x4 p;
    if (s == 0) { p.x = pk2(x[0], x[1]); p.y = pk2(x[2], x[3]); p.z = pk2(x[4], x[5]); p.w = pk2(x[6], x[7]); }
    else        { p.x = pk2(x[8], x[9]); p.y = pk2(x[10], x[11]); p.z = pk2(x[12], x[13]); p.w = pk2(x[14], x[15]); }
    return __builtin_bit_cast(bf16x8, p);
}
#ifndef SCAN_PRIO
#define SCAN_PRIO 0
#endif
constexpr int SC_STG0 = 0, SC_STG1 = 57344, SC_OB0 = 114688, SC_OB1 = 132096, SC_NW = 149504;
#define MFMA32(a, b, c) __builtin_amdgcn_mfma_f32_32x32x16_bf16((a), (b), (c), 0, 0, 0)

template <int MODE>
DI void gdn_scan_block(const Params& P, LAS unsigned char* lds, int gi) {
    int tid = threadIdx.x; asm volatile("" : "+v"(tid)); const int lane = tid & 63, wave = __builtin_amdgcn_readfirstlane(tid >> 6);
    const int h = gi & 3, b = gi >> 2, ci0 = gi * NCHUNK, Rb = b * TSEQ;
    const unsigned char* stg = P.ws + WS_GDNI + (size_t)ci0 * GDNI_STG;
    const bf16_t* proj = (const bf16_t*)(P.ws + WS_BIG);
    if (wave < 4) {
        const int r = lane & 31, hh = lane >> 5, w = wave;
#if SCAN_PRIO
        __builtin_amdgcn_s_setprio(SCAN_PRIO);
#endif
        f32x16 S[4];
#pragma unroll
        for (int T = 0; T < 4; ++T) S[T] = (f32x16){0.f, 0.f, 0.f, 0.f, 0.f, 0.f, 0.f, 0.f, 0.f, 0.f, 0.f, 0.f, 0.f, 0.f, 0.f, 0.f};
        u32x4 wvn[2][2]; float gtn;
        {
            const unsigned char* wv = P.ws + WS_GDNWV + (size_t)ci0 * 16384;
#pragma unroll
            for (int mt = 0; mt < 2; ++mt) { const u32x4* src = (const u32x4*)(wv + (((w * 2 + mt) * 64 + lane) << 5)); wvn[mt][0] = src[0]; wvn[mt][1] = src[1]; }
            gtn = ((const float*)(P.ws + WS_GT))[ci0];
        }
        BAR_LDS();
        for (int n = 0; n < NCHUNK; ++n) {
            const int cur = (n & 1) ? SC_STG1 : SC_STG0, ob = (n & 1) ? SC_OB1 : SC_OB0;
            if (MODE & 1) { BAR_LDS(); continue; }
            f32x16 U[2], O[2];
            const float gt = gtn;
#pragma unroll
            for (int mt = 0; mt < 2; ++mt) {
                const u32x4 a = wvn[mt][0], c = wvn[mt][1];
                U[mt][0] = bflo(a.x); U[mt][1] = bfhi(a.x); U[mt][2] = bflo(a.y); U[mt][3] = bfhi(a.y); U[mt][4] = bflo(a.z); U[mt][5] = bfhi(a.z); U[mt][6] = bflo(a.w); U[mt][7] = bfhi(a.w);
                U[mt][8] = bflo(c.x); U[mt][9] = bfhi(c.x); U[mt][10] = bflo(c.y); U[mt][11] = bfhi(c.y); U[mt][12] = bflo(c.z); U[mt][13] = bfhi(c.z); U[mt][14] = bflo(c.w); U[mt][15] = bfhi(c.w);
            }
#define RD_WK(ks, mt) (*(const LAS bf16x8*)(lds + cur + GDNI_WK + img256(32 * (mt) + r, 2 * (ks) + hh)))
#define RD_QD(ks, mt) (*(const LAS bf16x8*)(lds + cur + GDNI_QD + img256(32 * (mt) + r, 2 * (ks) + hh)))
#define RD_QK(ks, mt) (*(const LAS bf16x8*)(lds + cur + GDNI_QK + img128(32 * (mt) + r, 2 * (ks) + hh)))
#define RD_KT(ks, T)  (*(const LAS bf16x8*)(lds + cur + GDNI_KT + img128(32 * (T) + r, 2 * (ks) + hh)))
#define SCHED_FENCE() __builtin_amdgcn_sched_barrier(0)
#define RD_UO(F, ks) do { F[0] = RD_WK(ks, 0); F[1] = RD_WK(ks, 1); F[2] = RD_QD(ks, 0); F[3] = RD_QD(ks, 1); } while (0)
#define MM_UO(F, ks) do { const bf16x8 sb_ = pack_acc(S[(ks) >> 1], (ks) & 1); U[0] = MFMA32(F[0], sb_, U[0]); U[1] = MFMA32(F[1], sb_, U[1]); O[0] = MFMA32(F[2], sb_, O[0]); O[1] = MFMA32(F[3], sb_, O[1]); } while (0)
            bf16x8 FA[4], FB[4];
            O[0] = (f32x16){0.f, 0.f, 0.f, 0.f, 0.f, 0.f, 0.f, 0.f, 0.f, 0.f, 0.f, 0.f, 0.f, 0.f, 0.f, 0.f}; O[1] = O[0];
            RD_UO(FA, 0); RD_UO(FB, 1); SCHED_FENCE();
            MM_UO(FA, 0); SCHED_FENCE(); RD_UO(FA, 2); SCHED_FENCE();
            MM_UO(FB, 1); SCHED_FENCE(); RD_UO(FB, 3); SCHED_FENCE();
            MM_UO(FA, 2); SCHED_FENCE(); RD_UO(FA, 4); SCHED_FENCE();
            MM_UO(FB, 3); SCHED_FENCE(); RD_UO(FB, 5); SCHED_FENCE();
            MM_UO(FA, 4); SCHED_FENCE(); RD_UO(FA, 6); SCHED_FENCE();
            MM_UO(FB, 5); SCHED_FENCE(); RD_UO(FB, 7); SCHED_FENCE();
            MM_UO(FA, 6); SCHED_FENCE();
            FA[0] = RD_QK(0, 0); FA[1] = RD_QK(0, 1); FA[2] = RD_QK(1, 0); FA[3] = RD_QK(1, 1); SCHED_FENCE();
            MM_UO(FB, 7); SCHED_FENCE();
            FB[0] = RD_QK(2, 1); FB[1] = RD_QK(3, 1); FB[2] = RD_KT(0, 0); FB[3] = RD_KT(1, 0); SCHED_FENCE();
            bf16x8 Ub[4];
#pragma unroll
            for (int k = 0; k < 4; ++k) Ub[k] = pack_acc(U[k >> 1], k & 1);
            if (n + 1 < NCHUNK) {
                const unsigned char* wv = P.ws + WS_GDNWV + (size_t)(ci0 + n + 1) * 16384;
#pragma unroll
                for (int mt = 0; mt < 2; ++mt) { const u32x4* src = (const u32x4*)(wv + (((w * 2 + mt) * 64 + lane) << 5)); wvn[mt][0] = src[0]; wvn[mt][1] = src[1]; }
                gtn = ((const float*)(P.ws + WS_GT))[ci0 + n + 1];
            }
            O[0] = MFMA32(FA[0], Ub[0], O[0]); O[1] = MFMA32(FA[1], Ub[0], O[1]); O[0] = MFMA32(FA[2], Ub[1], O[0]); O[1] = MFMA32(FA[3], Ub[1], O[1]); SCHED_FENCE();
            FA[0] = RD_KT(2, 0); FA[1] = RD_KT(3, 0); FA[2] = RD_KT(0, 1); FA[3] = RD_KT(1, 1); SCHED_FENCE();
            S[0] = S[0] * gt;
            O[1] = MFMA32(FB[0], Ub[2], O[1]); O[1] = MFMA32(FB[1], Ub[3], O[1]); S[0] = MFMA32(FB[2], Ub[0], S[0]); S[0] = MFMA32(FB[3], Ub[1], S[0]); SCHED_FENCE();
            FB[0] = RD_KT(2, 1); FB[1] = RD_KT(3, 1); FB[2] = RD_KT(0, 2); FB[3] = RD_KT(1, 2); SCHED_FENCE();
            S[1] = S[1] * gt;
            S[0] = MFMA32(FA[0], Ub[2], S[0]); S[0] = MFMA32(FA[1], Ub[3], S[0]); S[1] = MFMA32(FA[2], Ub[0], S[1]); S[1] = MFMA32(FA[3], Ub[1], S[1]); SCHED_FENCE();
            FA[0] = RD_KT(2, 2); FA[1] = RD_KT(3, 2); FA[2] = RD_KT(0, 3); FA[3] = RD_KT(1, 3); SCHED_FENCE();
            S[2] = S[2] * gt;
            S[1] = MFMA32(FB[0], Ub[2], S[1]); S[1] = MFMA32(FB[1], Ub[3], S[1]); S[2] = MFMA32(FB[2], Ub[0], S[2]); S[2] = MFMA32(FB[3], Ub[1], S[2]); SCHED_FENCE();
            FB[0] = RD_KT(2, 3); FB[1] = RD_KT(3, 3); SCHED_FENCE();
            S[3] = S[3] * gt;
            S[2] = MFMA32(FA[0], Ub[2], S[2]); S[2] = MFMA32(FA[1], Ub[3], S[2]); S[3] = MFMA32(FA[2], Ub[0], S[3]); S[3] = MFMA32(FA[3], Ub[1], S[3]); SCHED_FENCE();
#pragma unroll
            for (int mt = 0; mt < 2; ++mt)
#pragma unroll
                for (int e = 0; e < 16; ++e) { const int i = 32 * mt + (e & 3) + 8 * (e >> 2) + 4 * hh;
                    *(LAS bf16_t*)(lds + ob + i * 272 + (32 * w + r) * 2) = f2bf(O[mt][e]); }
            S[3] = MFMA32(FB[0], Ub[2], S[3]); S[3] = MFMA32(FB[1], Ub[3], S[3]);
#undef RD_UO
#undef MM_UO
#undef RD_WK
#undef RD_QD
#undef RD_QK
#undef RD_KT
#undef SCHED_FENCE
            BAR_LDS();
        }
#if SCAN_PRIO
        __builtin_amdgcn_s_setprio(0);
#endif
        if (MODE == 0) {
        float* so = P.out + O_PGDN + (size_t)gi * 128 * 128;
#pragma unroll
        for (int T = 0; T < 4; ++T)
#pragma unroll
            for (int e = 0; e < 16; ++e) so[(32 * T + (e & 3) + 8 * (e >> 2) + 4 * hh) * 128 + 32 * w + r] = S[T][e];
        } else { float acc_ = 0.f; for (int T = 0; T < 4; ++T) acc_ += S[T][0]; if (acc_ == 123.456f) P.out[0] = acc_; }
    } else {
        bf16_t* mix = (bf16_t*)(P.ws + WS_MIX);
        const int t2 = tid - 256; int i = t2 >> 2, qd = t2 & 3;
        unsigned lo16 = (unsigned)t2 * 16u;
        asm volatile("" : "+v"(lo16));
        u32x4 nxA[14], nxB[14], zA[4], zB[4];
#define LOADNX(X, c_) do { _Pragma("unroll") for (int k = 0; k < 14; ++k) X[k] = *(const u32x4*)(stg + (size_t)(c_) * GDNI_STG + k * 4096 + lo16); } while (0)
#define WRITENX(X, off_) do { _Pragma("unroll") for (int k = 0; k < 14; ++k) *(LAS u32x4*)(lds + (off_) + k * 4096 + lo16) = X[k]; } while (0)
#define LOADZ(Z, c_) do { const u32x4* zp_ = (const u32x4*)(P.ws + WS_ZS + (size_t)(ci0 + ((MODE & 8) ? ((c_) & 3) : (c_))) * 16384 + i * 256 + qd * 64); _Pragma("unroll") for (int k = 0; k < 4; ++k) Z[k] = zp_[k]; } while (0)
#define POST(Z, c_, ob_) do { \
            float ssq = 0.f; \
            _Pragma("unroll") for (int k = 0; k < 4; ++k) { const u32x4 ov = *(const LAS u32x4*)(lds + (ob_) + i * 272 + qd * 64 + k * 16); \
                const float a0 = bflo(ov.x), a1 = bfhi(ov.x), a2 = bflo(ov.y), a3 = bfhi(ov.y), a4 = bflo(ov.z), a5 = bfhi(ov.z), a6 = bflo(ov.w), a7 = bfhi(ov.w); \
                ssq += (a0 * a0 + a1 * a1) + (a2 * a2 + a3 * a3) + (a4 * a4 + a5 * a5) + (a6 * a6 + a7 * a7); } \
            ssq += __shfl_xor(ssq, 1); ssq += __shfl_xor(ssq, 2); \
            const float rstd = rsqrtf(ssq * (1.0f / 128.0f) + EPS); \
            u32x4* mp = (u32x4*)(mix + (size_t)(Rb + (c_) * 64 + i) * D + h * 128 + 32 * qd); \
            _Pragma("unroll") for (int k = 0; k < 4; ++k) { const u32x4 ov = *(const LAS u32x4*)(lds + (ob_) + i * 272 + qd * 64 + k * 16); \
                const float y0 = bflo(ov.x) * rstd * bflo(Z[k].x), y1 = bfhi(ov.x) * rstd * bfhi(Z[k].x); \
                const float y2 = bflo(ov.y) * rstd * bflo(Z[k].y), y3 = bfhi(ov.y) * rstd * bfhi(Z[k].y); \
                const float y4 = bflo(ov.z) * rstd * bflo(Z[k].z), y5 = bfhi(ov.z) * rstd * bfhi(Z[k].z); \
                const float y6 = bflo(ov.w) * rstd * bflo(Z[k].w), y7 = bfhi(ov.w) * rstd * bfhi(Z[k].w); \
                const u32x4 res_ = (u32x4){pk2(y0, y1), pk2(y2, y3), pk2(y4, y5), pk2(y6, y7)}; if (MODE == 0) mp[k] = res_; else if (res_.x == 0x12345678u && res_.y == 0x9abcdef0u) mp[k] = res_; asm volatile("" ::: "memory"); } } while (0)
        LOADNX(nxA, 0); LOADNX(nxB, 1);
        __builtin_amdgcn_sched_barrier(0);
        WRITENX(nxA, SC_STG0); WRITENX(nxB, SC_STG1);
        __builtin_amdgcn_sched_barrier(0);
        LOADZ(zA, 0); LOADZ(zB, 1); LOADNX(nxA, 2); LOADNX(nxB, 3);
        BAR_LDS();
        for (int n = 0; n < NCHUNK; n += 2) {
            asm volatile("" : "+v"(i), "+v"(qd), "+v"(lo16));
            BAR_LDS();
            if (!(MODE & 2)) { POST(zA, n, SC_OB0); }
            if (n + 2 < NCHUNK) { if (!(MODE & 2)) LOADZ(zA, n + 2); if (!(MODE & 4)) WRITENX(nxA, SC_STG0); }
            if (n + 4 < NCHUNK && !(MODE & 4)) LOADNX(nxA, n + 4);
            BAR_LDS();
            if (!(MODE & 2)) { POST(zB, n + 1, SC_OB1); }
            if (n + 3 < NCHUNK) { if (!(MODE & 2)) LOADZ(zB, n + 3); if (!(MODE & 4)) WRITENX(nxB, SC_STG1); }
            if (n + 5 < NCHUNK && !(MODE & 4)) LOADNX(nxB, n + 5);
        }
#undef LOADNX
#undef WRITENX
#undef LOADZ
#undef POST
        if (MODE == 0) for (int idx = t2; idx < 3 * 384; idx += 256) { const int j = idx / 384, c = idx % 384, col = (c >> 7) * 512 + h * 128 + (c & 127);
            P.out[O_PGDNCONV + ((size_t)b * 3 + j) * 1536 + col] = bf2f(proj[(size_t)(Rb + TSEQ - 3 + j) * NIN + col]); }
    }
}
constexpr int LR_CW = 0;
constexpr int LR_CAR = 2048;
constexpr int LR_WL = 10240, LR_WSZ = 9216, LR_WB = 84992;
DI void lru_block(const Params& P, LAS unsigned char* lds, int li) {
    int tid = threadIdx.x; asm volatile("" : "+v"(tid)); const int lane = tid & 63, wave = __builtin_amdgcn_readfirstlane(tid >> 6);
    const int nb = li & 7, b = li >> 3, Rb = b * TSEQ;
    const bf16_t* proj = (const bf16_t*)(P.ws + WS_BIG);
    bf16_t* mix = (bf16_t*)(P.ws + WS_MIX);
    const int fr = lane & 15, fq = lane >> 4;
    LAS float* CW = (LAS float*)(lds + LR_CW);
    LAS float* XT = (LAS float*)(lds + LR_WL + wave * LR_WSZ);
    LAS bf16_t* GT = (LAS bf16_t*)(lds + LR_WL + wave * LR_WSZ + 4352);
    LAS bf16_t* YT = (LAS bf16_t*)(lds + LR_WL + wave * LR_WSZ + 6656);
    if (tid < 256) CW[tid] = P.in[I_CONVL][(tid >> 6) * 512 + nb * 64 + (tid & 63)]; else if (tid < 320) CW[tid] = P.in[I_CONVLB][nb * 64 + (tid - 256)];
    float cba[4], cbx[4], csp[4];
#pragma unroll
    for (int ct = 0; ct < 4; ++ct) { const int oc = 16 * ct + fr;
        cba[ct] = P.in[I_LBA][nb * 64 + oc]; cbx[ct] = P.in[I_LBX][nb * 64 + oc]; csp[ct] = 8.0f * softplusf_(-P.in[I_LLAM][nb * 64 + oc]); }
    { const int gsel = wave >> 2, ct = wave & 3, oc = 16 * ct + fr; const float* W = P.in[gsel ? I_LWX : I_LWA] + (size_t)nb * 4096;
#pragma unroll
      for (int ks = 0; ks < 2; ++ks) { unsigned pw[4];
#pragma unroll
          for (int j = 0; j < 4; ++j) { const int i0 = 32 * ks + 8 * fq + 2 * j; pw[j] = pk2(W[i0 * 64 + oc], W[(i0 + 1) * 64 + oc]); }
          *(LAS u32x4*)(lds + LR_WB + (((gsel * 4 + ct) * 2 + ks) * 64 + lane) * 16) = (u32x4){pw[0], pw[1], pw[2], pw[3]}; } }
    float hb[4] = {0.f, 0.f, 0.f, 0.f};
    u32x4 xin[4][2], gin[2];
#define LR_LOAD(it_) do { const int tb_ = (it_) * 128 + 16 * wave; \
        _Pragma("unroll") for (int j = 0; j < 4; ++j) { const int t = tb_ + fr + j - 3; \
            _Pragma("unroll") for (int ks = 0; ks < 2; ++ks) { xin[j][ks] = (u32x4){0u, 0u, 0u, 0u}; \
                if (t >= 0) xin[j][ks] = *(const u32x4*)(proj + (size_t)(Rb + t) * NIN + 2560 + nb * 64 + 32 * ks + 8 * fq); } } \
        _Pragma("unroll") for (int k = 0; k < 2; ++k) { const int p_ = lane + 64 * k; gin[k] = *(const u32x4*)(proj + (size_t)(Rb + tb_ + (p_ >> 3)) * NIN + 2048 + nb * 64 + 8 * (p_ & 7)); } } while (0)
    LR_LOAD(0);
    __syncthreads();
    for (int it = 0; it < TSEQ / 128; ++it) {
        const int tb = it * 128 + 16 * wave, par = it & 1;
        float xr[2][8];
#pragma unroll
        for (int ks = 0; ks < 2; ++ks) {
            const LAS float* cwp = CW + 32 * ks + 8 * fq;
            const f32x4 b0 = *(const LAS f32x4*)(cwp + 256), b1 = *(const LAS f32x4*)(cwp + 260);
            float acc8[8] = {b0[0], b0[1], b0[2], b0[3], b1[0], b1[1], b1[2], b1[3]};
#pragma unroll
            for (int j = 0; j < 4; ++j) { const f32x4 w0 = *(const LAS f32x4*)(cwp + 64 * j), w1 = *(const LAS f32x4*)(cwp + 64 * j + 4); const u32x4 x = xin[j][ks];
                acc8[0] += w0[0] * bflo(x.x); acc8[1] += w0[1] * bfhi(x.x); acc8[2] += w0[2] * bflo(x.y); acc8[3] += w0[3] * bfhi(x.y);
                acc8[4] += w1[0] * bflo(x.z); acc8[5] += w1[1] * bfhi(x.z); acc8[6] += w1[2] * bflo(x.w); acc8[7] += w1[3] * bfhi(x.w); }
#pragma unroll
            for (int e = 0; e < 8; ++e) xr[ks][e] = acc8[e];
        }
        const u32x4 g0 = gin[0], g1 = gin[1];
        if (it + 1 < TSEQ / 128) LR_LOAD(it + 1);
#pragma unroll
        for (int ks = 0; ks < 2; ++ks) { LAS float* d = XT + fr * 68 + 32 * ks + 8 * fq;
            *(LAS f32x4*)d = (f32x4){xr[ks][0], xr[ks][1], xr[ks][2], xr[ks][3]}; *(LAS f32x4*)(d + 4) = (f32x4){xr[ks][4], xr[ks][5], xr[ks][6], xr[ks][7]}; }
        *(LAS u32x4*)(GT + (lane >> 3) * 72 + 8 * (lane & 7)) = g0; *(LAS u32x4*)(GT + (8 + (lane >> 3)) * 72 + 8 * (lane & 7)) = g1;
        bf16x8 af[2];
#pragma unroll
        for (int ks = 0; ks < 2; ++ks) af[ks] = __builtin_bit_cast(bf16x8, (u32x4){pk2(xr[ks][0], xr[ks][1]), pk2(xr[ks][2], xr[ks][3]), pk2(xr[ks][4], xr[ks][5]), pk2(xr[ks][6], xr[ks][7])});
        f32x4 ra[4], ia[4];
#pragma unroll
        for (int ct = 0; ct < 4; ++ct) { ra[ct] = (f32x4){0.f, 0.f, 0.f, 0.f}; ia[ct] = ra[ct];
#pragma unroll
            for (int ks = 0; ks < 2; ++ks) { const bf16x8 wa_ = *(const LAS bf16x8*)(lds + LR_WB + (((0 * 4 + ct) * 2 + ks) * 64 + lane) * 16), wx_ = *(const LAS bf16x8*)(lds + LR_WB + (((1 * 4 + ct) * 2 + ks) * 64 + lane) * 16);
                ra[ct] = __builtin_amdgcn_mfma_f32_16x16x32_bf16(af[ks], wa_, ra[ct], 0, 0, 0); ia[ct] = __builtin_amdgcn_mfma_f32_16x16x32_bf16(af[ks], wx_, ia[ct], 0, 0, 0); } }
        asm volatile("s_waitcnt lgkmcnt(0)" ::: "memory");
        float hl[4][4], pl[4][4], Ae[4], Be[4];
#pragma unroll
        for (int ct = 0; ct < 4; ++ct) {
            float h = 0.f, pr = 1.f;
#pragma unroll
            for (int r = 0; r < 4; ++r) {
                const float rg = sigmoidf_(ra[ct][r] + cba[ct]), ig = sigmoidf_(ia[ct][r] + cbx[ct]);
                const float a = __expf(-rg * csp[ct]);
                const float bco = __builtin_amdgcn_sqrtf(fmaxf(fmaf(-a, a, 1.0f), 0.f)) * ig * XT[(4 * fq + r) * 68 + 16 * ct + fr];
                h = a * h + bco; pr = pr * a; hl[ct][r] = h; pl[ct][r] = pr;
            }
            float A = pr, B = h;
            { const float pa = __shfl_up(A, 16), pb = __shfl_up(B, 16); if (fq >= 1) { B = A * pb + B; A = A * pa; } }
            { const float pa = __shfl_up(A, 32), pb = __shfl_up(B, 32); if (fq >= 2) { B = A * pb + B; A = A * pa; } }
            const float ea = __shfl_up(A, 16), eb = __shfl_up(B, 16);
            Ae[ct] = (fq >= 1) ? ea : 1.f; Be[ct] = (fq >= 1) ? eb : 0.f;
            if (fq == 3) { LAS float* c = (LAS float*)(lds + LR_CAR) + ((par * 8 + wave) * 2) * 64 + 16 * ct + fr; c[0] = A; c[64] = B; }
        }
        BAR_LDS();
        float hin[4];
#pragma unroll
        for (int ct = 0; ct < 4; ++ct) {
            float h = hb[ct]; hin[ct] = h;
#pragma unroll
            for (int v = 0; v < 8; ++v) { const LAS float* c = (const LAS float*)(lds + LR_CAR) + ((par * 8 + v) * 2) * 64 + 16 * ct + fr;
                h = c[0] * h + c[64]; if (v + 1 == wave) hin[ct] = h; }
            hb[ct] = h;
        }
#pragma unroll
        for (int ct = 0; ct < 4; ++ct)
#pragma unroll
            for (int r = 0; r < 4; ++r) {
                const float hw = hl[ct][r] + pl[ct][r] * Be[ct], pw = pl[ct][r] * Ae[ct];
                const float hfin = hw + pw * hin[ct];
                const float g = bf2f(GT[(4 * fq + r) * 72 + 16 * ct + fr]);
                YT[(4 * fq + r) * 72 + 16 * ct + fr] = f2bf(gelu_tanh(g) * hfin);
            }
        asm volatile("s_waitcnt lgkmcnt(0)" ::: "memory");
#pragma unroll
        for (int k = 0; k < 2; ++k) { const int p_ = lane + 64 * k;
            *(u32x4*)(mix + (size_t)(Rb + tb + (p_ >> 3)) * D + 512 + nb * 64 + 8 * (p_ & 7)) = *(const LAS u32x4*)(YT + (p_ >> 3) * 72 + 8 * (p_ & 7)); }
    }
#undef LR_LOAD
    if (wave == 0 && fq == 0) {
#pragma unroll
        for (int ct = 0; ct < 4; ++ct) P.out[O_PLRU + (size_t)b * 512 + nb * 64 + 16 * ct + fr] = hb[ct];
    }
    if (tid < 192) { const int j = tid >> 6, c = tid & 63; P.out[O_PLRUCONV + ((size_t)b * 3 + j) * 512 + nb * 64 + c] = bf2f(proj[(size_t)(Rb + TSEQ - 3 + j) * NIN + 2560 + nb * 64 + c]); }
}

DI void sample_ab_block(const Params& P, LAS unsigned char* lds, int sb) {
    int tid = threadIdx.x; asm volatile("" : "+v"(tid)); const int lane = tid & 63, wave = __builtin_amdgcn_readfirstlane(tid >> 6);
    const bf16_t* proj = (const bf16_t*)(P.ws + WS_BIG);
    bf16_t* mix = (bf16_t*)(P.ws + WS_MIX);
    LAS float* xr = (LAS float*)lds;
    {
        const int c = tid;
        const float* cw = P.in[I_CONVL];
        const float w0 = cw[c], w1 = cw[512 + c], w2 = cw[1024 + c], w3 = cw[1536 + c], cb = P.in[I_CONVLB][c];
#pragma unroll
        for (int k = 0; k < 2; ++k) {
            const int s = 2 * sb + k, r = MP + s;
            const float* buf = P.in[I_SLRUCONV] + (size_t)s * 3 * 512;
            const float xn = bf2f(proj[(size_t)r * NIN + 2560 + c]);
            const float b0 = buf[c], b1 = buf[512 + c], b2 = buf[1024 + c];
            xr[k * 512 + c] = w0 * b0 + w1 * b1 + w2 * b2 + w3 * xn + cb;
            float* co = P.out + O_SLRUCONV + (size_t)s * 3 * 512;
            co[c] = b1; co[512 + c] = b2; co[1024 + c] = xn;
        }
        __syncthreads();
        const int nb = c >> 6, oc = c & 63;
        const float* wa = P.in[I_LWA] + (size_t)nb * 4096 + oc; const float* wx = P.in[I_LWX] + (size_t)nb * 4096 + oc;
        float ra0 = P.in[I_LBA][c], ia0 = P.in[I_LBX][c], ra1 = ra0, ia1 = ia0;
#pragma unroll 1
        for (int i0 = 0; i0 < 64; i0 += 32) {
            float va[32], vx[32];
#pragma unroll
            for (int i = 0; i < 32; ++i) { va[i] = wa[(i0 + i) * 64]; vx[i] = wx[(i0 + i) * 64]; }
            __builtin_amdgcn_sched_barrier(0);
#pragma unroll
            for (int i = 0; i < 32; ++i) { const float x0 = xr[nb * 64 + i0 + i], x1 = xr[512 + nb * 64 + i0 + i];
                ra0 += x0 * va[i]; ia0 += x0 * vx[i]; ra1 += x1 * va[i]; ia1 += x1 * vx[i]; }
        }
        const float sp = softplusf_(-P.in[I_LLAM][c]);
#pragma unroll
        for (int k = 0; k < 2; ++k) {
            const int s = 2 * sb + k, r = MP + s;
            const float rg = sigmoidf_(k ? ra1 : ra0), ig = sigmoidf_(k ? ia1 : ia0);
            const float la = -8.0f * rg * sp;
            const float a = __expf(la), bb = sqrtf(-expm1f(2.0f * la)) * ig * xr[k * 512 + c];
            const float hnew = a * P.in[I_SLRU][(size_t)s * 512 + c] + bb;
            P.out[O_SLRU + (size_t)s * 512 + c] = hnew;
            mix[(size_t)r * D + 512 + c] = f2bf(gelu_tanh(bf2f(proj[(size_t)r * NIN + 2048 + c])) * hnew);
        }
    }
    __syncthreads();
    {
        const int k = wave >> 2, h = wave & 3, s = 2 * sb + k, r = MP + s;
        LAS float* qk = (LAS float*)(lds + 4096) + wave * 256;
        const float* buf = P.in[I_SGDNCONV] + (size_t)s * 3 * 1536; const float* cw = P.in[I_CONVG];
        float* co = P.out + O_SGDNCONV + (size_t)s * 3 * 1536;
        float val[3][2];
#pragma unroll
        for (int wh = 0; wh < 3; ++wh)
#pragma unroll
            for (int p = 0; p < 2; ++p) { const int col = wh * 512 + h * 128 + 64 * p + lane;
                const float xn = bf2f(proj[(size_t)r * NIN + col]);
                const float b0 = buf[col], b1 = buf[1536 + col], b2 = buf[3072 + col];
                val[wh][p] = siluf_(cw[col] * b0 + cw[1536 + col] * b1 + cw[3072 + col] * b2 + cw[4608 + col] * xn);
                co[col] = b1; co[1536 + col] = b2; co[3072 + col] = xn; }
        const float ssq = wave_sum(val[0][0] * val[0][0] + val[0][1] * val[0][1]), ssk = wave_sum(val[1][0] * val[1][0] + val[1][1] * val[1][1]);
        const float rq = rsqrtf(ssq + EPS) * 0.08838834764831845f, rk = rsqrtf(ssk + EPS);
        qk[lane] = val[0][0] * rq; qk[64 + lane] = val[0][1] * rq; qk[128 + lane] = val[1][0] * rk; qk[192 + lane] = val[1][1] * rk;
        const float* BA = (const float*)(P.ws + WS_BA) + (size_t)r * 8;
        const float beta = sigmoidf_(BA[h]);
        const float eg = __expf(-__expf(P.in[I_ALOG][h]) * softplusf_(BA[4 + h] + P.in[I_DTB][h]));
        asm volatile("s_waitcnt lgkmcnt(0)" ::: "memory");
        const float* S0 = P.in[I_SGDN] + ((size_t)s * 4 + h) * 16384; float* S1 = P.out + O_SGDN + ((size_t)s * 4 + h) * 16384;
        float pr0 = 0.f, pr1 = 0.f, qs0 = 0.f, qs1 = 0.f;
#pragma unroll 1
        for (int d0 = 0; d0 < 128; d0 += 32) {
            const float* sp = S0 + (size_t)d0 * 128 + lane;
            float a[32], bq[32];
#pragma unroll
            for (int d = 0; d < 32; ++d) { a[d] = sp[d * 128]; bq[d] = sp[d * 128 + 64]; }
#pragma unroll
            for (int d = 0; d < 32; ++d) { const float kd = qk[128 + d0 + d], qd_ = qk[d0 + d]; pr0 += kd * a[d]; pr1 += kd * bq[d]; qs0 += qd_ * a[d]; qs1 += qd_ * bq[d]; }
        }
        const float qkdot = wave_sum(qk[lane] * qk[128 + lane] + qk[64 + lane] * qk[192 + lane]);
        const float dv0 = beta * (val[2][0] - eg * pr0), dv1 = beta * (val[2][1] - eg * pr1);
        const float o0 = eg * qs0 + qkdot * dv0, o1 = eg * qs1 + qkdot * dv1;
#pragma unroll 1
        for (int d0 = 0; d0 < 128; d0 += 32) {
            const float* sp = S0 + (size_t)d0 * 128 + lane; float* dp = S1 + (size_t)d0 * 128 + lane;
            float a[32], bq[32];
#pragma unroll
            for (int d = 0; d < 32; ++d) { a[d] = sp[d * 128]; bq[d] = sp[d * 128 + 64]; }
#pragma unroll
            for (int d = 0; d < 32; ++d) { const float kd = qk[128 + d0 + d]; dp[d * 128] = a[d] * eg + kd * dv0; dp[d * 128 + 64] = bq[d] * eg + kd * dv1; }
        }
        const float rstd = rsqrtf(wave_sum(o0 * o0 + o1 * o1) * (1.0f / 128.0f) + EPS);
#pragma unroll
        for (int p = 0; p < 2; ++p) { const int e = 64 * p + lane;
            const float z = bf2f(proj[(size_t)r * NIN + 1536 + h * 128 + e]);
            mix[(size_t)r * D + h * 128 + e] = f2bf((p ? o1 : o0) * rstd * P.in[I_GNW][e] * siluf_(z)); }
    }
}
#ifndef AT_KVREP
#define AT_KVREP 1
#endif
constexpr int AT_K = 0, AT_V = 32768, AT_O = 65536, AT_ORS = 136;
typedef short s16x4 __attribute__((ext_vector_type(4)));
DI int at_vst(int k, int c) { const int kk = (k & ~0xC) | ((k & 4) << 1) | ((k & 8) >> 1); return ((kk >> 3) * 2 + (c >> 5)) * 512 + ((kk & 7) * 32 + (c & 31)) * 2; }
DI float max3_(float a, float b, float c) { float d; asm("v_max3_f32 %0, %1, %2, %3" : "=v"(d) : "v"(a), "v"(b), "v"(c)); return d; }
DI float alibi_slope(int hq) { return exp2f(-0.5f * (float)(hq + 1)); }
template <int MODE>
DI void attn_prompt_run(const Params& P, LAS unsigned char* lds, int first, int cnt) {
    int tid0 = threadIdx.x; asm volatile("" : "+v"(tid0)); const int wave = __builtin_amdgcn_readfirstlane(tid0 >> 6);
    const bf16_t* qkv = (const bf16_t*)(P.ws + WS_BIG);
    bf16_t* att = (bf16_t*)(P.ws + WS_MIX);
    u32x4 kraw[4], vraw[4];
#define AT_LOADKV(it_) do { const int kvh_ = (it_) & 3, qb_ = ((it_) >> 2) & 15, b_ = (it_) >> 6, Rq_ = b_ * TSEQ + qb_ * 128; \
        _Pragma("unroll") for (int rep = 0; rep < 4; ++rep) { const int idx = tid0 + 512 * rep; \
            { const int row = idx >> 3, ch = idx & 7; kraw[rep] = (u32x4){0u, 0u, 0u, 0u}; \
              if (qb_ > 0 || row >= 128) kraw[rep] = *(const u32x4*)(qkv + (size_t)(Rq_ - 128 + row) * NQKV + 1024 + kvh_ * 64 + 8 * ch); \
              vraw[rep] = (u32x4){0u, 0u, 0u, 0u}; \
              if (qb_ > 0 || row >= 128) vraw[rep] = *(const u32x4*)(qkv + (size_t)(Rq_ - 128 + row) * NQKV + 1280 + kvh_ * 64 + 8 * ch); } } } while (0)
    bf16x8 qf[2][4];
#define AT_LOADQ(rep_, it_) do { const int kvh_ = (it_) & 3, qb_ = ((it_) >> 2) & 15, b_ = (it_) >> 6, Rq_ = b_ * TSEQ + qb_ * 128, wi_ = wave + 8 * (rep_), ln_ = tid0 & 63; \
        _Pragma("unroll") for (int ks = 0; ks < 4; ++ks) qf[rep_][ks] = *(const bf16x8*)(qkv + (size_t)(Rq_ + 32 * (wi_ & 3) + (ln_ & 31)) * NQKV + (kvh_ * 4 + (wi_ >> 2)) * 64 + 16 * ks + 8 * (ln_ >> 5)); } while (0)
    if (cnt > 0) { AT_LOADKV(first); AT_LOADQ(0, first); AT_LOADQ(1, first); }
    LAS float* sinks_l = (LAS float*)(lds + AT_O + 8 * 32 * AT_ORS);
    if (tid0 < 16) sinks_l[tid0] = P.in[I_SINKS][tid0];
    for (int kk = 0; kk < cnt; ++kk) {
        const int it = first + kk;
        int tid = tid0; asm volatile("" : "+v"(tid));
        const int lane = tid & 63;
        const int kvh = it & 3, qb = (it >> 2) & 15, b = it >> 6;
        const int Rq = b * TSEQ + qb * 128;
        BAR_LDS();
#pragma unroll
        for (int rep = 0; rep < 4; ++rep) {
            const int idx = tid + 512 * rep;
            { const int row = idx >> 3, ch = idx & 7; *(LAS u32x4*)(lds + AT_K + img128(row, ch)) = kraw[rep]; *(LAS u32x4*)(lds + AT_V + at_vst(row, 8 * ch)) = vraw[rep]; }
        }
        const int r = lane & 31, hh = lane >> 5;
        BAR_LDS();
#pragma unroll
        for (int rep = 0; rep < (MODE == 1 ? 0 : 2); ++rep) {
            const int wi = wave + 8 * rep, g = wi >> 2, q0 = 32 * (wi & 3), hq = kvh * 4 + g;
            const float L2E = 1.4426950408889634f;
            const float slope = alibi_slope(hq) * L2E, sink = sinks_l[hq] * L2E;
            const int ktmin = (qb > 0) ? 0 : 4 - (wi & 3);
            f32x16 sc[5];
#pragma unroll
            for (int kt = 0; kt < 5; ++kt) {
                f32x16 a = {0.f, 0.f, 0.f, 0.f, 0.f, 0.f, 0.f, 0.f, 0.f, 0.f, 0.f, 0.f, 0.f, 0.f, 0.f, 0.f};
#pragma unroll
                for (int ks = 0; ks < 4; ++ks) { const bf16x8 kf = *(const LAS bf16x8*)(lds + AT_K + img128(q0 + 32 * kt + r, 2 * ks + hh)); a = MFMA32(kf, qf[rep][ks], a); }
                sc[kt] = a;
            }
            if (kk + 1 < cnt) { AT_LOADQ(rep, it + 1); if (rep == AT_KVREP) AT_LOADKV(it + 1); }
            float m = sink; f32x2 sum2 = {0.f, 0.f};
            if (MODE != 3) {
            const float tl = slope * (float)(4 * hh - 128 - r);
            const int dl = r - 4 * hh;
            const f32x2 C2 = {0.125f * L2E, 0.125f * L2E};
            f32x2 bias2[8];
#pragma unroll
            for (int e2 = 0; e2 < 8; ++e2) { const int rowc = ((2 * e2) & 3) + 8 * ((2 * e2) >> 2); bias2[e2] = (f32x2){tl + slope * (float)rowc, tl + slope * (float)(rowc + 1)}; }
#pragma unroll
            for (int kt = 0; kt < 5; ++kt) {
                float mt = -1e30f;
#pragma unroll
                for (int e2 = 0; e2 < 8; ++e2) { const int e0 = 2 * e2, rowc = (e0 & 3) + 8 * (e0 >> 2);
                    f32x2 sv = (f32x2){sc[kt][e0], sc[kt][e0 + 1]} * C2 + bias2[e2];
                    if (kt == 0) { sv.x = (rowc < dl) ? -1e30f : sv.x; sv.y = (rowc + 1 < dl) ? -1e30f : sv.y; }
                    if (kt == 4) { sv.x = (rowc > dl) ? -1e30f : sv.x; sv.y = (rowc + 1 > dl) ? -1e30f : sv.y; }
                    sc[kt][e0] = sv.x; sc[kt][e0 + 1] = sv.y; mt = max3_(mt, sv.x, sv.y); }
                mt += slope * (float)(32 * kt);
                m = fmaxf(m, (kt >= ktmin) ? mt : -1e30f);
            }
            m = fmaxf(m, __shfl_xor(m, 32));
#pragma unroll
            for (int kt = 0; kt < 5; ++kt) {
                const float ck = (kt >= ktmin) ? slope * (float)(32 * kt) - m : -1e30f;
                const f32x2 ck2 = {ck, ck};
#pragma unroll
                for (int e2 = 0; e2 < 8; ++e2) { f32x2 p = (f32x2){sc[kt][2 * e2], sc[kt][2 * e2 + 1]} + ck2;
                    p.x = __builtin_amdgcn_exp2f(p.x); p.y = __builtin_amdgcn_exp2f(p.y);
                    sc[kt][2 * e2] = p.x; sc[kt][2 * e2 + 1] = p.y; sum2 += p; }
            }
            }
            float sum = sum2.x + sum2.y;
            sum += __shfl_xor(sum, 32);
            const float inv = __builtin_amdgcn_rcpf(sum + __builtin_amdgcn_exp2f(sink - m));
            f32x16 O[2];
#pragma unroll
            for (int dt = 0; dt < 2; ++dt) O[dt] = (f32x16){0.f, 0.f, 0.f, 0.f, 0.f, 0.f, 0.f, 0.f, 0.f, 0.f, 0.f, 0.f, 0.f, 0.f, 0.f, 0.f};
            const LAS unsigned char* vb0 = lds + AT_V + q0 * 128 + hh * 1024 + ((lane >> 2) & 3) * 64 + ((lane >> 4) & 1) * 32 + (lane & 3) * 8;
#pragma unroll
            for (int kt = 0; kt < 5; ++kt) {
#pragma unroll
                for (int s2 = 0; s2 < 2; ++s2) {
                    const bf16x8 pa = pack_acc(sc[kt], s2);
#pragma unroll
                    for (int dt = 0; dt < 2; ++dt) {
                        const LAS unsigned char* vp = vb0 + (32 * kt + 16 * s2) * 128 + dt * 512;
                        const s16x4 lo = __builtin_amdgcn_ds_read_tr16_b64_v4i16((LAS s16x4*)vp), hi = __builtin_amdgcn_ds_read_tr16_b64_v4i16((LAS s16x4*)(vp + 256));
                        const bf16x8 vb = __builtin_bit_cast(bf16x8, (short __attribute__((ext_vector_type(8)))){lo[0], lo[1], lo[2], lo[3], hi[0], hi[1], hi[2], hi[3]});
                        O[dt] = MFMA32(vb, pa, O[dt]);
                    }
                }
            }
            LAS unsigned char* ot = lds + AT_O + wave * (32 * AT_ORS);
#pragma unroll
            for (int dt = 0; dt < 2; ++dt)
#pragma unroll
                for (int g4 = 0; g4 < 4; ++g4) {
                    const u32x2 w = {pk2(O[dt][4 * g4] * inv, O[dt][4 * g4 + 1] * inv), pk2(O[dt][4 * g4 + 2] * inv, O[dt][4 * g4 + 3] * inv)};
                    *(LAS u32x2*)(ot + r * AT_ORS + (32 * dt + 8 * g4 + 4 * hh) * 2) = w;
                }
#pragma unroll
            for (int i = 0; i < 4; ++i) { const int row = 8 * i + (lane >> 3), ch = lane & 7;
                const u32x4 w = *(const LAS u32x4*)(ot + row * AT_ORS + ch * 16);
                if (MODE != 2 || w.x == 0x12345679u) *(u32x4*)(att + (size_t)(Rq + q0 + row) * D + hq * 64 + 8 * ch) = w; }
            asm volatile("" ::: "memory");
        }
        if (qb == 15) {
            for (int idx = tid; idx < 128 * 64; idx += 512) { const int j = idx >> 6, d = idx & 63;
                const bf16_t kv = *(const LAS bf16_t*)(lds + AT_K + img128(128 + j, d >> 3) + (d & 7) * 2);
                const bf16_t vv = *(const LAS bf16_t*)(lds + AT_V + at_vst(128 + j, d));
                P.out[O_PSWAK + (((size_t)b * 128 + j) * 4 + kvh) * 64 + d] = bf2f(kv);
                P.out[O_PSWAV + (((size_t)b * 128 + j) * 4 + kvh) * 64 + d] = bf2f(vv); }
        }
    }
#undef AT_LOADKV
#undef AT_LOADQ
}

DI void attn_sample_item(const Params& P, LAS unsigned char* lds, int s) {
    int tid = threadIdx.x; asm volatile("" : "+v"(tid));
    const int hq = tid >> 5, sub = tid & 31, kvh = hq >> 2, r = MP + s;
    const bf16_t* qkv = (const bf16_t*)(P.ws + WS_BIG);
    bf16_t* att = (bf16_t*)(P.ws + WS_MIX);
    LAS float* qs = (LAS float*)lds;
    LAS float* kn = qs + 1024;
    LAS float* vn = kn + 256;
    LAS float* pp = vn + 256;
    __syncthreads();
    { const unsigned w = *(const unsigned*)(qkv + (size_t)r * NQKV + hq * 64 + 2 * sub); qs[hq * 64 + 2 * sub] = bflo(w); qs[hq * 64 + 2 * sub + 1] = bfhi(w); }
    if (tid < 256) kn[tid] = bf2f(qkv[(size_t)r * NQKV + 1024 + tid]); else vn[tid - 256] = bf2f(qkv[(size_t)r * NQKV + 1280 + (tid - 256)]);
    __syncthreads();
    const float slope = alibi_slope(hq), sink = P.in[I_SINKS][hq];
    const float* ck = P.in[I_CK] + (size_t)s * 128 * 256 + kvh * 64; const float* cv = P.in[I_CV] + (size_t)s * 128 * 256 + kvh * 64;
    float sv[5]; float m = sink;
#pragma unroll
    for (int mm = 0; mm < 4; ++mm) { const int j = sub + 32 * mm; const f32x4* kr = (const f32x4*)(ck + (size_t)j * 256); float acc = 0.f;
#pragma unroll
        for (int c = 0; c < 16; ++c) { const f32x4 kv = kr[c]; const f32x4 qv = *(const LAS f32x4*)(qs + hq * 64 + 4 * c); acc += (kv[0] * qv[0] + kv[1] * qv[1]) + (kv[2] * qv[2] + kv[3] * qv[3]); }
        sv[mm] = acc * 0.125f - slope * (float)(128 - j); m = fmaxf(m, sv[mm]); }
    { float acc = 0.f;
#pragma unroll
        for (int c = 0; c < 64; ++c) acc += kn[kvh * 64 + c] * qs[hq * 64 + c];
        sv[4] = acc * 0.125f; m = fmaxf(m, sv[4]); }
#pragma unroll
    for (int o = 1; o < 32; o <<= 1) m = fmaxf(m, __shfl_xor(m, o));
    float sum = 0.f;
#pragma unroll
    for (int mm = 0; mm < 4; ++mm) { const float p = __expf(sv[mm] - m); pp[hq * 132 + sub + 32 * mm] = p; sum += p; }
#pragma unroll
    for (int o = 1; o < 32; o <<= 1) sum += __shfl_xor(sum, o);
    const float pnew = __expf(sv[4] - m);
    const float inv = 1.0f / (sum + pnew + __expf(sink - m));
    __syncthreads();
    float o0 = pnew * vn[kvh * 64 + 2 * sub], o1 = pnew * vn[kvh * 64 + 2 * sub + 1];
#pragma unroll 32
    for (int j = 0; j < 128; ++j) { const float p = pp[hq * 132 + j]; const f32x2 vv = *(const f32x2*)(cv + (size_t)j * 256 + 2 * sub); o0 += p * vv[0]; o1 += p * vv[1]; }
    *(unsigned*)(att + (size_t)r * D + hq * 64 + 2 * sub) = pk2(o0 * inv, o1 * inv);
    float* ok = P.out + O_SSWAK + (size_t)s * 128 * 256; float* ov = P.out + O_SSWAV + (size_t)s * 128 * 256;
    if (tid < 256) ok[127 * 256 + tid] = kn[tid]; else ov[127 * 256 + (tid - 256)] = vn[tid - 256];
}

template <int DRY>
DI void final_norm(const Params& P, int vcu, int G, int m0) {
    int tid = threadIdx.x; asm volatile("" : "+v"(tid)); const int lane = tid & 63, wave = tid >> 6;
    const float* ss4 = (const float*)(P.ws + WS_SS) + 4 * (size_t)MPAD; const float* w = P.in[I_NFIN];
    const bf16_t* XB = (const bf16_t*)(P.ws + WS_XB);
    f32x4 wv[4];
#pragma unroll
    for (int j = 0; j < 4; ++j) wv[j] = *((const f32x4*)w + 2 * lane + 128 * (j >> 1) + (j & 1));
    for (int m = m0 + vcu * 8 + wave; m < MREAL; m += G * 8) {
        const float rs = rsqrtf(ss4[m] * (1.0f / 1024.0f) + EPS);
        const u32x4 a = *((const u32x4*)(XB + (size_t)m * D) + lane), b = *((const u32x4*)(XB + (size_t)m * D) + 64 + lane);
        f32x4* row = (f32x4*)(P.out + (size_t)m * D);
        const f32x4 o0 = (f32x4){bflo(a.x), bfhi(a.x), bflo(a.y), bfhi(a.y)} * rs * wv[0], o1 = (f32x4){bflo(a.z), bfhi(a.z), bflo(a.w), bfhi(a.w)} * rs * wv[1];
        const f32x4 o2 = (f32x4){bflo(b.x), bfhi(b.x), bflo(b.y), bfhi(b.y)} * rs * wv[2], o3 = (f32x4){bflo(b.z), bfhi(b.z), bflo(b.w), bfhi(b.w)} * rs * wv[3];
        if (!DRY || (o0[0] == 123.4567f && o1[1] == 7.654321f)) { row[2 * lane] = o0; row[2 * lane + 1] = o1; row[128 + 2 * lane] = o2; row[128 + 2 * lane + 1] = o3; }
    }
}
constexpr int N_PHASES = 13;
#ifndef DUP_FULL
#define DUP_FULL 0
#endif
#ifndef TAILRES_DUP
#define TAILRES_DUP 1
#endif
#ifndef FUSE_FINAL
#define FUSE_FINAL 1
#endif
#ifndef P8_PROBE
#define P8_PROBE 0
#endif
#ifndef TAIL_DUP
#define TAIL_DUP 1
#endif
#ifndef P12_DUP
#define P12_DUP 0
#endif
#ifndef PREP_PROBE_MODE
#define PREP_PROBE_MODE 0
#endif
__global__ void __launch_bounds__(512, 2) hybrid_fwd(Params P) {
    extern __shared__ __attribute__((aligned(16))) unsigned char lds_raw[];
    LAS unsigned char* lds = (LAS unsigned char*)lds_raw;
    const int tid = threadIdx.x, G = gridDim.x, bx = blockIdx.x;
    const int vcu = (G % 8 == 0) ? (bx % 8) * (G / 8) + bx / 8 : bx;
    volatile LAS unsigned* MISC = (volatile LAS unsigned*)(lds + LDS_MISC);
    if (tid < 64) MISC[tid] = 0u;
    __syncthreads();
    XcdBarrier bar = xcd_barrier_post((unsigned*)(P.ws + WS_CTL), MISC + 8);
    const int lo = P.ph_lo, hi = P.ph_hi;
#ifndef PH_MASK
#define PH_MASK 0x1fff
#endif
#define IN(k) ((((PH_MASK) >> (k)) & 1) && lo <= (k) && (k) < hi)
#ifndef DUP_BAR
#define DUP_BAR 1
#endif
#define SEAM(k) do { if (IN(k) && IN((k) + 1)) { for (int b_ = 0; b_ < DUP_BAR; ++b_) xcd_barrier(bar); } } while (0)
#ifndef DUP_MASK
#define DUP_MASK 0
#endif
#define NREP(k) ((((DUP_MASK) >> (k)) & 1) ? 2 : 1)
    bf16_t* Wb = (bf16_t*)(P.ws + WS_W);
    bf16_t* XB = (bf16_t*)(P.ws + WS_XB); bf16_t* BIG = (bf16_t*)(P.ws + WS_BIG); bf16_t* MIX = (bf16_t*)(P.ws + WS_MIX);
    float* SS = (float*)(P.ws + WS_SS);
    bf16_t* XB0 = (bf16_t*)P.out;

    if (IN(0)) for (int rep_ = 0; rep_ < NREP(0); ++rep_) { p0_prologue(P, lds, vcu, G); __syncthreads(); }
    SEAM(0);
    if (IN(1)) for (int rep_ = 0; rep_ < NREP(1); ++rep_) {
        pg8::Gemm g{XB0, Wb + W_IN, MP, NIN, D}; pg8::StaticOrder S; S.init(MP, NIN, G, bx);
        pg8::EpiScaleBf16 E{BIG, NIN, SS, DUP_FULL ? 0 : rep_};
        pg8::gemm_phase(lds, g, S, E);
        pg8::TailArgs t{XB0, Wb + W_IN, D, NIN, BIG, NIN, SS, nullptr, nullptr, nullptr, -1, {nullptr, nullptr}, {nullptr, nullptr}};
        if (rep_ == 0) for (int tr_ = 0; tr_ < TAIL_DUP; ++tr_) pg8::gemm_tail<pg8::TAIL_SCALE>(t, G);
    }
    SEAM(1);
    if (IN(2)) for (int rep_ = 0; rep_ < NREP(2); ++rep_) { if (rep_ == 0) gdn_prep_phase<0>(P, lds, bx, G); else gdn_prep_phase<PREP_PROBE_MODE>(P, lds, bx, G); }
    SEAM(2);
    if (IN(3)) for (int rep_ = 0; rep_ < NREP(3); ++rep_) {
        for (int u = bx; u < 256; u += G) {
#ifndef P3_PART
#define P3_PART 7
#endif
#ifndef PREP_PROBE_MODE
#define PREP_PROBE_MODE 0
#endif
#ifndef DUP_P3
#define DUP_P3 0
#endif
#ifndef SCAN_PROBE_MODE
#define SCAN_PROBE_MODE 0
#endif
#ifndef P3_SKIP
#define P3_SKIP 0
#endif
            if (u < 64) { if (!(P3_SKIP & 1)) for (int r2 = 0; r2 < ((DUP_P3 & 1) ? 2 : 1); ++r2) { if (r2 == 0) gdn_scan_block<0>(P, lds, u); else gdn_scan_block<SCAN_PROBE_MODE>(P, lds, u); __syncthreads(); } }
            else if (u < 192) { if (!(P3_SKIP & 2)) for (int r2 = 0; r2 < ((DUP_P3 & 2) ? 2 : 1); ++r2) { lru_block(P, lds, u - 64); __syncthreads(); } }
            else { if (!(P3_SKIP & 4)) for (int r2 = 0; r2 < ((DUP_P3 & 4) ? 2 : 1); ++r2) { sample_ab_block(P, lds, u - 192); __syncthreads(); } }
            __syncthreads();
        }
    }
    SEAM(3);
    if (IN(4)) for (int rep_ = 0; rep_ < NREP(4); ++rep_) {
        pg8::Gemm g{MIX, Wb + W_OUTAB, MP, D, D}; pg8::StaticOrder S; S.init(MP, D, G, bx);
        pg8::EpiResidual E{XB0, XB, SS + 1 * (size_t)MPAD, rep_, lds};
        pg8::gemm_phase(lds, g, S, E);
        pg8::TailArgs t{MIX, Wb + W_OUTAB, D, D, nullptr, 0, nullptr, XB0, XB, SS + 1 * (size_t)MPAD, 0, {(const f32x4*)P.in[I_CK], (const f32x4*)P.in[I_CV]}, {(f32x4*)(P.out + O_SSWAK), (f32x4*)(P.out + O_SSWAV)}};
        if (rep_ == 0) pg8::gemm_tail_res(t, G, lds);
    }
    SEAM(4);
    if (IN(5)) for (int rep_ = 0; rep_ < NREP(5); ++rep_) {
        pg8::Gemm g{XB, Wb + W_GU0, MP, NGU, D}; pg8::StaticOrder S; S.init(MP, NGU, G, bx);
        pg8::EpiSwiglu E{BIG, SS + 1 * (size_t)MPAD};
        pg8::gemm_phase(lds, g, S, E);
        pg8::TailArgs t{XB, Wb + W_GU0, D, FF, BIG, FF, SS + 1 * (size_t)MPAD, nullptr, nullptr, nullptr, -1, {nullptr, nullptr}, {nullptr, nullptr}};
        for (int tr_ = 0; tr_ < TAIL_DUP; ++tr_) pg8::gemm_tail<pg8::TAIL_SWIGLU>(t, G);
    }
    SEAM(5);
    if (IN(6)) for (int rep_ = 0; rep_ < NREP(6); ++rep_) {
        pg8::Gemm g{BIG, Wb + W_DN0, MP, D, FF}; pg8::StaticOrder S; S.init(MP, D, G, bx);
        pg8::EpiResidual E{XB, XB, SS + 2 * (size_t)MPAD, rep_, lds};
        pg8::gemm_phase(lds, g, S, E);
        pg8::TailArgs t{BIG, Wb + W_DN0, FF, D, nullptr, 0, nullptr, XB, XB, SS + 2 * (size_t)MPAD, 1, {(const f32x4*)P.in[I_CK], (const f32x4*)P.in[I_CV]}, {(f32x4*)(P.out + O_SSWAK), (f32x4*)(P.out + O_SSWAV)}};
        if (rep_ == 0) pg8::gemm_tail_res(t, G, lds);
    }
    SEAM(6);
    if (IN(7)) {
        pg8::Gemm g{XB, Wb + W_QKV, MP, NQKV, D}; pg8::StaticOrder S; S.init(MP, NQKV, G, bx);
        pg8::EpiScaleBf16 E{BIG, NQKV, SS + 2 * (size_t)MPAD, 0};
        pg8::gemm_phase(lds, g, S, E);
        pg8::TailArgs t{XB, Wb + W_QKV, D, NQKV, BIG, NQKV, SS + 2 * (size_t)MPAD, nullptr, nullptr, nullptr, -1, {nullptr, nullptr}, {nullptr, nullptr}};
        for (int tr_ = 0; tr_ < TAIL_DUP; ++tr_) pg8::gemm_tail<pg8::TAIL_SCALE>(t, G);
    }
    SEAM(7);
    if (IN(8)) for (int rep_ = 0; rep_ < NREP(8); ++rep_) {
#ifndef P8_PART
#define P8_PART 3
#endif
        if (G == 256) {
#ifndef P8_SPLIT
#define P8_SPLIT 3
#endif
            if (rep_ == 0) {
            if (bx < NS) { attn_sample_item(P, lds, bx); attn_prompt_run<0>(P, lds, P8_SPLIT * bx, P8_SPLIT); }
            else { attn_prompt_run<0>(P, lds, 128 * P8_SPLIT + (8 - P8_SPLIT) * (bx - NS), 8 - P8_SPLIT); }
            } else {
            if (bx < NS) { if (!(P8_PROBE & 16)) attn_sample_item(P, lds, bx); attn_prompt_run<(P8_PROBE & 15)>(P, lds, P8_SPLIT * bx, P8_SPLIT); }
            else { attn_prompt_run<(P8_PROBE & 15)>(P, lds, 128 * P8_SPLIT + (8 - P8_SPLIT) * (bx - NS), 8 - P8_SPLIT); }
            }
        } else {
            for (int s = bx; s < NS; s += G) attn_sample_item(P, lds, s);
            for (int it = bx; it < 1024; it += G) attn_prompt_run<0>(P, lds, it, 1);
        }
    }
    SEAM(8);
    if (IN(9)) for (int rep_ = 0; rep_ < NREP(9); ++rep_) {
        if (FUSE_FINAL) { unsigned long long* sl_ = (unsigned long long*)(P.ws + WS_BA); for (int i = bx * 512 + tid; i < 128 * 1024; i += G * 512) sl_[i] = 0ull; }
        pg8::Gemm g{MIX, Wb + W_OUTC, MP, D, D}; pg8::StaticOrder S; S.init(MP, D, G, bx);
        pg8::EpiResidual E{XB, XB, SS + 3 * (size_t)MPAD, rep_, lds};
        pg8::gemm_phase(lds, g, S, E);
        pg8::TailArgs t{MIX, Wb + W_OUTC, D, D, nullptr, 0, nullptr, XB, XB, SS + 3 * (size_t)MPAD, 2, {(const f32x4*)P.in[I_CK], (const f32x4*)P.in[I_CV]}, {(f32x4*)(P.out + O_SSWAK), (f32x4*)(P.out + O_SSWAV)}};
        if (rep_ == 0) pg8::gemm_tail_res(t, G, lds);
    }
    SEAM(9);
    if (IN(10)) {
        pg8::Gemm g{XB, Wb + W_GU1, MP, NGU, D}; pg8::StaticOrder S; S.init(MP, NGU, G, bx);
        pg8::EpiSwiglu E{BIG, SS + 3 * (size_t)MPAD};
        pg8::gemm_phase(lds, g, S, E);
        pg8::TailArgs t{XB, Wb + W_GU1, D, FF, BIG, FF, SS + 3 * (size_t)MPAD, nullptr, nullptr, nullptr, -1, {nullptr, nullptr}, {nullptr, nullptr}};
        for (int tr_ = 0; tr_ < TAIL_DUP; ++tr_) pg8::gemm_tail<pg8::TAIL_SWIGLU>(t, G);
    }
    SEAM(10);
    if (IN(11)) {
        pg8::Gemm g{BIG, Wb + W_DN1, MP, D, FF}; pg8::StaticOrder S; S.init(MP, D, G, bx);
        if (FUSE_FINAL && G == 256) { pg8::EpiResidualFinal E{XB, P.out, P.in[I_NFIN], (unsigned long long*)(P.ws + WS_BA), lds}; pg8::gemm_phase(lds, g, S, E); }
        else { pg8::EpiResidual E{XB, XB, SS + 4 * (size_t)MPAD, 0, lds}; pg8::gemm_phase(lds, g, S, E); }
        pg8::TailArgs t{BIG, Wb + W_DN1, FF, D, nullptr, 0, nullptr, XB, XB, SS + 4 * (size_t)MPAD, 3, {(const f32x4*)P.in[I_CK], (const f32x4*)P.in[I_CV]}, {(f32x4*)(P.out + O_SSWAK), (f32x4*)(P.out + O_SSWAV)}};
        pg8::gemm_tail_res(t, G, lds);
    }
    SEAM(11);
    if (IN(12)) final_norm<0>(P, vcu, G, (FUSE_FINAL && G == 256) ? MP : 0);
#undef IN
#undef SEAM
}

#ifndef MK_N_LAUNCHES
#define MK_N_LAUNCHES 1
#endif
extern "C" void kernel_launch(void* const* d_in, const int* in_sizes, int n_in, void* d_out, int out_size, void* d_ws, size_t ws_size, hipStream_t stream) {
    static int grid = 0;
    if (grid == 0) {
        if (n_in != 29 || out_size != (int)O_END || ws_size < WS_END) { fprintf(stderr, "kernel_launch: unexpected shapes: n_in %d out %d ws %zu (need %zu)\n", n_in, out_size, ws_size, (size_t)WS_END); grid = -1; return; }
        int dev = 0, cus = 0;
        if (hipGetDevice(&dev) != hipSuccess || hipDeviceGetAttribute(&cus, hipDeviceAttributeMultiprocessorCount, dev) != hipSuccess) { grid = -1; return; }
        if (hipFuncSetAttribute((const void*)hybrid_fwd, hipFuncAttributeMaxDynamicSharedMemorySize, LDS_BYTES) != hipSuccess) { fprintf(stderr, "kernel_launch: hipFuncSetAttribute failed\n"); grid = -1; return; }
        int per_cu = 0;
        if (hipOccupancyMaxActiveBlocksPerMultiprocessor(&per_cu, (const void*)hybrid_fwd, 512, LDS_BYTES) != hipSuccess || per_cu < 1) fprintf(stderr, "kernel_launch: occupancy query says %d blocks per CU\n", per_cu);
        (void)hipGetLastError();
        grid = cus;
    }
    if (grid < 0) return;
    Params p{};
    for (int i = 0; i < 29; ++i) p.in[i] = (const float*)d_in[i];
    p.out = (float*)d_out; p.ws = (unsigned char*)d_ws;
    if (MK_N_LAUNCHES == 1) {
        (void)hipMemsetAsync((char*)d_ws + WS_CTL, 0, CTL_BYTES, stream);
        p.ph_lo = 0; p.ph_hi = N_PHASES;
        hipLaunchKernelGGL(hybrid_fwd, dim3(grid), dim3(512), LDS_BYTES, stream, p);
    } else {
        (void)hipMemsetAsync((char*)d_ws + WS_CTL, 0, CTL_BYTES, stream);
        for (int ph = 0; ph < N_PHASES; ++ph) { p.ph_lo = ph; p.ph_hi = ph + 1; hipLaunchKernelGGL(hybrid_fwd, dim3(grid), dim3(512), LDS_BYTES, stream, p); }
    }
    const hipError_t le = hipPeekAtLastError();
    if (le != hipSuccess) fprintf(stderr, "kernel_launch: launch failed: %s\n", hipGetErrorName(le));
}
```

Before: 1.822 ms.

## Retune barrier, sample attention, GDN prefetch, and move SWA cache copy

Bundles many unrelated tweaks into the persistent fused kernel. The cross-XCD barrier now spins on the top counter instead of a separate generation word, and rsqrtf becomes the hardware rsq builtin. Row-norm preprocessing is unrolled three rows deep with a butterfly transpose-reduce, and GDN conv weights are cached in LDS per head. GDN WK output is staged through LDS for coalesced stores, the next-chunk loads are hoisted earlier, and the MFMA fragment pipeline gets triple buffering. Sample attention is restructured so threads work per key and per value column, and the SWA cache shift copy moves from the GEMM tails into the GDN phase. This adds register and LDS pressure and changes sync ordering.

```diff
diff --git a/kernel.hip b/kernel.hip
--- a/kernel.hip
+++ b/kernel.hip
@@ -123,9 +123,8 @@
             __builtin_amdgcn_fence(__ATOMIC_RELEASE, "agent");
             asm volatile("s_waitcnt vmcnt(0)" ::: "memory");
             const unsigned og = xb_add(&bar[XB_TOP], 1u);
-            const unsigned tg = og / nx;
-            if (og + 1u == (tg + 1u) * nx) xb_add(&bar[XB_TOPGEN], 1u);
-            else XB_SPIN(xb_ld(&bar[XB_TOPGEN]) == tg, bar);
+            const unsigned tgt = (og / nx + 1u) * nx;
+            if (og + 1u != tgt) XB_SPIN(xb_ld(&bar[XB_TOP]) < tgt, bar);
             __builtin_amdgcn_fence(__ATOMIC_ACQUIRE, "agent");
             xb_add(&bar[XB_XGEN(b.x)], 1u);
             asm volatile("s_waitcnt vmcnt(0)" ::: "memory");
@@ -204,7 +203,7 @@
 #pragma unroll
             for (int m = 0; m < 4; ++m) {
                 const int r = row0 + ai * HALF + m * 16;
-                const float rs = rsqrtf(pre[ai * 4 + m] * (1.0f / 1024.0f) + EPS);
+                const float rs = __builtin_amdgcn_rsqf(pre[ai * 4 + m] * (1.0f / 1024.0f) + EPS);
                 bf16_t* rowp = O + (size_t)r * ldc + col0;
 #pragma unroll
                 for (int bj = 0; bj < 2; ++bj) {
@@ -229,7 +228,7 @@
 #pragma unroll
             for (int m = 0; m < 4; ++m) {
                 const int r = row0 + ai * HALF + m * 16;
-                const float rs = rsqrtf(pre[ai * 4 + m] * (1.0f / 1024.0f) + EPS), rs2 = rs * rs, rsl = -1.4426950408889634f * rs;
+                const float rs = __builtin_amdgcn_rsqf(pre[ai * 4 + m] * (1.0f / 1024.0f) + EPS), rs2 = rs * rs, rsl = -1.4426950408889634f * rs;
                 float hv[8];
 #pragma unroll
                 for (int n = 0; n < 2; ++n)
@@ -348,7 +347,7 @@
                 for (unsigned sp = 0; (unsigned)v != 1u && sp < (1u << 22); ++sp) { __builtin_amdgcn_s_sleep(1); v = __hip_atomic_load(p, __ATOMIC_RELAXED, __HIP_MEMORY_SCOPE_AGENT); }
                 tot += __uint_as_float((unsigned)(v >> 32));
             }
-            rsrow[row] = rsqrtf(tot * (1.0f / 1024.0f) + EPS);
+            rsrow[row] = __builtin_amdgcn_rsqf(tot * (1.0f / 1024.0f) + EPS);
         }
         asm volatile("s_waitcnt lgkmcnt(0)" ::: "memory");
         __builtin_amdgcn_s_barrier();
@@ -405,10 +404,10 @@
 #undef TL_MMA
         const int m = 16 * mt + fr, c = 16 * nt + 4 * fq;
         if (MODE == TAIL_SCALE) {
-            const float rs = rsqrtf(t.ss_in[MP + m] * (1.0f / 1024.0f) + EPS);
+            const float rs = __builtin_amdgcn_rsqf(t.ss_in[MP + m] * (1.0f / 1024.0f) + EPS);
             *(u32x2*)(t.O + (size_t)(MP + m) * t.ldo + c) = (u32x2){pk2(acc0[0] * rs, acc0[1] * rs), pk2(acc0[2] * rs, acc0[3] * rs)};
         } else if (MODE == TAIL_SWIGLU) {
-            const float rs = rsqrtf(t.ss_in[MP + m] * (1.0f / 1024.0f) + EPS);
+            const float rs = __builtin_amdgcn_rsqf(t.ss_in[MP + m] * (1.0f / 1024.0f) + EPS);
             float hv[4];
 #pragma unroll
             for (int j = 0; j < 4; ++j) { const float g = acc0[j] * rs, up = acc1[j] * rs; hv[j] = g * __builtin_amdgcn_rcpf(1.f + __expf(-g)) * up; }
@@ -630,8 +629,16 @@
 }
 #define P0_TR_LOAD(V, T) do { _Pragma("unroll") for (int i = 0; i < 16; ++i) V[i] = *(const f32x4*)((T).src + (size_t)(4 * i + (lane >> 4)) * (T).ldw + 4 * (lane & 15)); } while (0)
 DI void p0_tr_finish(const f32x4 (&V)[16], const TrItem& T, LAS float* scr, int lane) {
-#pragma unroll
-    for (int i = 0; i < 16; ++i) { const int kk = 4 * i + (lane >> 4); f32x4 v = V[i]; if (T.sc) v = v * T.sc[kk];
+    float scv[16];
+#pragma unroll
+    for (int i = 0; i < 16; ++i) scv[i] = 1.0f;
+    if (T.sc) {
+#pragma unroll
+        for (int i = 0; i < 16; ++i) scv[i] = T.sc[4 * i + (lane >> 4)];
+    }
+    __builtin_amdgcn_sched_barrier(0);
+#pragma unroll
+    for (int i = 0; i < 16; ++i) { const int kk = 4 * i + (lane >> 4); const f32x4 v = V[i] * scv[i];
         LAS float* d = scr + kk * 65 + 4 * (lane & 15); d[0] = v[0]; d[1] = v[1]; d[2] = v[2]; d[3] = v[3]; }
     asm volatile("s_waitcnt lgkmcnt(0)" ::: "memory");
     const int c = lane & 7;
@@ -683,32 +690,40 @@
                 const f32x4 a = *(const f32x4*)(win + (size_t)k * 3080 + 2048), b = *(const f32x4*)(win + (size_t)k * 3080 + 2052);
                 wq[j][e][0] = a[0] * gk; wq[j][e][1] = a[1] * gk; wq[j][e][2] = a[2] * gk; wq[j][e][3] = a[3] * gk;
                 wq[j][e][4] = b[0] * gk; wq[j][e][5] = b[1] * gk; wq[j][e][6] = b[2] * gk; wq[j][e][7] = b[3] * gk; }
-        f32x4 vn[4];
-#define P0_ROW_LOAD(m_) do { const float* xr_ = ((m_) < MP) ? P.in[I_XP] + (size_t)(m_) * D : P.in[I_XS] + (size_t)((m_) - MP) * D; \
-            _Pragma("unroll") for (int j = 0; j < 4; ++j) vn[j] = *((const f32x4*)xr_ + 64 * j + lane); } while (0)
-        if (gw < MREAL) P0_ROW_LOAD(gw);
-        for (int m = gw; m < MREAL; m += NGW) {
-            f32x4 v[4]; float s = 0.f; float dacc[8];
-#pragma unroll
-            for (int j = 0; j < 4; ++j) v[j] = vn[j];
-            if (m + NGW < MREAL) P0_ROW_LOAD(m + NGW);
-#pragma unroll
-            for (int c = 0; c < 8; ++c) dacc[c] = 0.f;
-#pragma unroll
-            for (int j = 0; j < 4; ++j) { s += (v[j][0] * v[j][0] + v[j][1] * v[j][1]) + (v[j][2] * v[j][2] + v[j][3] * v[j][3]);
-#pragma unroll
-                for (int e = 0; e < 4; ++e)
-#pragma unroll
-                    for (int c = 0; c < 8; ++c) dacc[c] += v[j][e] * wq[j][e][c]; }
-            s = wave_sum(s);
-#pragma unroll
-            for (int c = 0; c < 8; ++c) dacc[c] = wave_sum(dacc[c]);
-            const float rs = rsqrtf(s * (1.0f / 1024.0f) + EPS);
-            u32x2* o8 = (u32x2*)(XB + (size_t)m * D) + lane;
-#pragma unroll
-            for (int j = 0; j < 4; ++j) { u32x2 w; w.x = pk2(v[j][0], v[j][1]); w.y = pk2(v[j][2], v[j][3]); o8[64 * j] = w; }
-            if (lane == 0) { ss0[m] = s; *(f32x4*)(BA + (size_t)m * 8) = (f32x4){dacc[0] * rs, dacc[1] * rs, dacc[2] * rs, dacc[3] * rs}; *(f32x4*)(BA + (size_t)m * 8 + 4) = (f32x4){dacc[4] * rs, dacc[5] * rs, dacc[6] * rs, dacc[7] * rs}; }
-        }
+        f32x4 va[4], vb[4];
+#define P0_ROW_LOAD(V, m_) do { const float* xr_ = ((m_) < MP) ? P.in[I_XP] + (size_t)(m_) * D : P.in[I_XS] + (size_t)((m_) - MP) * D; \
+            _Pragma("unroll") for (int j = 0; j < 4; ++j) V[j] = *((const f32x4*)xr_ + 64 * j + lane); } while (0)
+#define P0_ROW_BODY(V, m, mnext) do { \
+            f32x4 v[4]; float s = 0.f; float dacc[8]; \
+            _Pragma("unroll") for (int j = 0; j < 4; ++j) v[j] = V[j]; \
+            if ((mnext) < MREAL) P0_ROW_LOAD(V, (mnext)); \
+            _Pragma("unroll") for (int c = 0; c < 8; ++c) dacc[c] = 0.f; \
+            _Pragma("unroll") for (int j = 0; j < 4; ++j) { s += (v[j][0] * v[j][0] + v[j][1] * v[j][1]) + (v[j][2] * v[j][2] + v[j][3] * v[j][3]); \
+                _Pragma("unroll") for (int e = 0; e < 4; ++e) \
+                    _Pragma("unroll") for (int c = 0; c < 8; ++c) dacc[c] += v[j][e] * wq[j][e][c]; } \
+            s = wave_sum(s); \
+              \
+            float t4[4], t2[2], t1; \
+            { const bool hi = lane & 1; _Pragma("unroll") for (int c = 0; c < 4; ++c) { const float snd = hi ? dacc[c] : dacc[c + 4], kp = hi ? dacc[c + 4] : dacc[c]; t4[c] = kp + __shfl_xor(snd, 1); } } \
+            { const bool hi = lane & 2; _Pragma("unroll") for (int c = 0; c < 2; ++c) { const float snd = hi ? t4[c] : t4[c + 2], kp = hi ? t4[c + 2] : t4[c]; t2[c] = kp + __shfl_xor(snd, 2); } } \
+            { const bool hi = lane & 4; const float snd = hi ? t2[0] : t2[1], kp = hi ? t2[1] : t2[0]; t1 = kp + __shfl_xor(snd, 4); } \
+            t1 += __shfl_xor(t1, 8); t1 += __shfl_xor(t1, 16); t1 += __shfl_xor(t1, 32); \
+            const float rs = rsqrtf(s * (1.0f / 1024.0f) + EPS); \
+            u32x2* o8 = (u32x2*)(XB + (size_t)(m) * D) + lane; \
+            _Pragma("unroll") for (int j = 0; j < 4; ++j) { u32x2 w; w.x = pk2(v[j][0], v[j][1]); w.y = pk2(v[j][2], v[j][3]); o8[64 * j] = w; } \
+            if (lane == 0) ss0[(m)] = s; \
+            if (lane < 8) BA[(size_t)(m) * 8 + 4 * (lane & 1) + 2 * ((lane >> 1) & 1) + ((lane >> 2) & 1)] = t1 * rs; \
+        } while (0)
+        f32x4 vc[4];
+        if (gw < MREAL) P0_ROW_LOAD(va, gw);
+        if (gw + NGW < MREAL) P0_ROW_LOAD(vb, gw + NGW);
+        if (gw + 2 * NGW < MREAL) P0_ROW_LOAD(vc, gw + 2 * NGW);
+        for (int m = gw; m < MREAL; m += 3 * NGW) {
+            P0_ROW_BODY(va, m, m + 3 * NGW);
+            if (m + NGW < MREAL) P0_ROW_BODY(vb, m + NGW, m + 4 * NGW);
+            if (m + 2 * NGW < MREAL) P0_ROW_BODY(vc, m + 2 * NGW, m + 5 * NGW);
+        }
+#undef P0_ROW_BODY
 #undef P0_ROW_LOAD
         float* ssz = (float*)(P.ws + WS_SS);
         for (int i = vcu * 512 + tid; i < 4 * MPAD; i += G * 512) ssz[MPAD + i] = 0.f;
@@ -720,6 +735,7 @@
 DI int img128(int row, int chunk) { const int L = row >> 1, slot = ((row & 1) << 3) | chunk; return L * 256 + ((slot ^ (L & 15)) << 4); }
 
 constexpr int GP_QF = 0, GP_AM = 0, GP_QKM = 17408, GP_KF = 33792, GP_VF = 67584, GP_QB = 101376, GP_KB = 118784, GP_SM = 136192, GP_AB = 137728, GP_TB = 146944;
+constexpr int GP_CW = 149504;
 constexpr int GDNI_WK = 0, GDNI_QD = 16384, GDNI_KT = 32768, GDNI_QK = 49152;
 
 template <int MODE>
@@ -737,6 +753,7 @@
                 if (n_ > 0 || t >= 0) raw[j] = *(const u32x4*)(proj + (size_t)(R0_ + t) * NIN + col_); } } \
         else if (wave == 6) { const float* BA_ = (const float*)(P.ws + WS_BA) + (size_t)(R0_ + lane) * 8; bav = BA_[h_]; aav = BA_[4 + h_]; } } while (0)
     GP_LOAD(bx);
+    int hprev = -1;
   for (int ci = bx; ci < NCHUNKS; ci += G) {
     tid = tid0; asm volatile("" : "+v"(tid));
     lane = tid & 63; g48 = tid % 48; seg = tid / 48; which = g48 >> 4; cg = g48 & 15;
@@ -745,13 +762,13 @@
     unsigned char* gout = MODE ? P.ws + 494 * MiB + (size_t)(ci & 127) * GDNI_STG : P.ws + WS_GDNI + (size_t)ci * GDNI_STG;
     BAR_LDS();
     if (tid >= 448) { const int t = tid - 448; SSQ[t] = 0.f; SSK[t] = 0.f; }
-    const u32x4* zsrc = (const u32x4*)(proj + (size_t)(R0 + (tid >> 3)) * NIN + 1536 + h * 128 + 16 * (tid & 7));
-    const u32x4 zr0 = zsrc[0], zr1 = zsrc[1];
+    if (h != hprev) { hprev = h;
+        for (int e = tid; e < 4 * 384; e += 512) { const int j = e / 384, c = e - j * 384; ((LAS float*)(lds + GP_CW))[e] = P.in[I_CONVG][j * 1536 + (c >> 7) * 512 + h * 128 + (c & 127)]; } }
+    BAR_LDS();
     f32x4 cw[4][2];
-    if (tid < 384) { const int col = which * 512 + h * 128 + 8 * cg;
-#pragma unroll
-        for (int j = 0; j < 4; ++j) { cw[j][0] = *(const f32x4*)(P.in[I_CONVG] + j * 1536 + col); cw[j][1] = *(const f32x4*)(P.in[I_CONVG] + j * 1536 + col + 4); } }
-    BAR_LDS();
+    if (tid < 384) {
+#pragma unroll
+        for (int j = 0; j < 4; ++j) { const LAS float* cp = (const LAS float*)(lds + GP_CW) + j * 384 + which * 128 + 8 * cg; cw[j][0] = *(const LAS f32x4*)cp; cw[j][1] = *(const LAS f32x4*)(cp + 4); } }
     if (tid < 384 && !(MODE & 2)) {
 #pragma unroll
         for (int tt = 0; tt < 8; ++tt) {
@@ -780,6 +797,8 @@
         BETA[t] = beta; GAM[t] = c; EG[t] = __expf(c);
         if (lane == 63 && MODE == 0) ((float*)(P.ws + WS_GT))[ci] = __expf(c);
     }
+    const u32x4* zsrc = (const u32x4*)(proj + (size_t)(R0 + (tid >> 3)) * NIN + 1536 + h * 128 + 16 * (tid & 7));
+    const u32x4 zr0 = zsrc[0], zr1 = zsrc[1];
     if (ci + G < NCHUNKS) GP_LOAD(ci + G);
     BAR_LDS();
     if (!(MODE & 32))
@@ -907,8 +926,13 @@
                 for (int bk = 0; bk < 4; ++bk)
 #pragma unroll
                     for (int r = 0; r < 4; ++r) { const int i = 16 * bk + 4 * q + r;
-                        *(bf16_t*)(gout + GDNI_WK + img256(i, pos >> 3) + (pos & 7) * 2) = f2bf(-R[bk][nt][r]); } }
-        }
+                        *(LAS bf16_t*)(lds + GP_QB + img256(i, pos >> 3) + (pos & 7) * 2) = f2bf(-R[bk][nt][r]); } }
+        }
+    }
+    if (!(MODE & 16)) {
+        BAR_LDS();
+#pragma unroll
+        for (int j = 0; j < 2; ++j) *(u32x4*)(gout + GDNI_WK + tid * 16 + 8192 * j) = *(const LAS u32x4*)(lds + GP_QB + tid * 16 + 8192 * j);
     }
     {
         const float* nwp = P.in[I_GNW] + 16 * (tid & 7);
@@ -969,6 +993,13 @@
                 U[mt][0] = bflo(a.x); U[mt][1] = bfhi(a.x); U[mt][2] = bflo(a.y); U[mt][3] = bfhi(a.y); U[mt][4] = bflo(a.z); U[mt][5] = bfhi(a.z); U[mt][6] = bflo(a.w); U[mt][7] = bfhi(a.w);
                 U[mt][8] = bflo(c.x); U[mt][9] = bfhi(c.x); U[mt][10] = bflo(c.y); U[mt][11] = bfhi(c.y); U[mt][12] = bflo(c.z); U[mt][13] = bfhi(c.z); U[mt][14] = bflo(c.w); U[mt][15] = bfhi(c.w);
             }
+            if (n + 1 < NCHUNK) {
+                const unsigned char* wv = P.ws + WS_GDNWV + (size_t)(ci0 + n + 1) * 16384;
+#pragma unroll
+                for (int mt = 0; mt < 2; ++mt) { const u32x4* src = (const u32x4*)(wv + (((w * 2 + mt) * 64 + lane) << 5)); wvn[mt][0] = src[0]; wvn[mt][1] = src[1]; }
+                gtn = ((const float*)(P.ws + WS_GT))[ci0 + n + 1];
+            }
+            __builtin_amdgcn_sched_barrier(0);
 #define RD_WK(ks, mt) (*(const LAS bf16x8*)(lds + cur + GDNI_WK + img256(32 * (mt) + r, 2 * (ks) + hh)))
 #define RD_QD(ks, mt) (*(const LAS bf16x8*)(lds + cur + GDNI_QD + img256(32 * (mt) + r, 2 * (ks) + hh)))
 #define RD_QK(ks, mt) (*(const LAS bf16x8*)(lds + cur + GDNI_QK + img128(32 * (mt) + r, 2 * (ks) + hh)))
@@ -976,15 +1007,15 @@
 #define SCHED_FENCE() __builtin_amdgcn_sched_barrier(0)
 #define RD_UO(F, ks) do { F[0] = RD_WK(ks, 0); F[1] = RD_WK(ks, 1); F[2] = RD_QD(ks, 0); F[3] = RD_QD(ks, 1); } while (0)
 #define MM_UO(F, ks) do { const bf16x8 sb_ = pack_acc(S[(ks) >> 1], (ks) & 1); U[0] = MFMA32(F[0], sb_, U[0]); U[1] = MFMA32(F[1], sb_, U[1]); O[0] = MFMA32(F[2], sb_, O[0]); O[1] = MFMA32(F[3], sb_, O[1]); } while (0)
-            bf16x8 FA[4], FB[4];
+            bf16x8 FA[4], FB[4], FC[4];
             O[0] = (f32x16){0.f, 0.f, 0.f, 0.f, 0.f, 0.f, 0.f, 0.f, 0.f, 0.f, 0.f, 0.f, 0.f, 0.f, 0.f, 0.f}; O[1] = O[0];
-            RD_UO(FA, 0); RD_UO(FB, 1); SCHED_FENCE();
-            MM_UO(FA, 0); SCHED_FENCE(); RD_UO(FA, 2); SCHED_FENCE();
-            MM_UO(FB, 1); SCHED_FENCE(); RD_UO(FB, 3); SCHED_FENCE();
-            MM_UO(FA, 2); SCHED_FENCE(); RD_UO(FA, 4); SCHED_FENCE();
-            MM_UO(FB, 3); SCHED_FENCE(); RD_UO(FB, 5); SCHED_FENCE();
-            MM_UO(FA, 4); SCHED_FENCE(); RD_UO(FA, 6); SCHED_FENCE();
-            MM_UO(FB, 5); SCHED_FENCE(); RD_UO(FB, 7); SCHED_FENCE();
+            RD_UO(FA, 0); RD_UO(FB, 1); RD_UO(FC, 2); SCHED_FENCE();
+            MM_UO(FA, 0); SCHED_FENCE(); RD_UO(FA, 3); SCHED_FENCE();
+            MM_UO(FB, 1); SCHED_FENCE(); RD_UO(FB, 4); SCHED_FENCE();
+            MM_UO(FC, 2); SCHED_FENCE(); RD_UO(FC, 5); SCHED_FENCE();
+            MM_UO(FA, 3); SCHED_FENCE(); RD_UO(FA, 6); SCHED_FENCE();
+            MM_UO(FB, 4); SCHED_FENCE(); RD_UO(FB, 7); SCHED_FENCE();
+            MM_UO(FC, 5); SCHED_FENCE();
             MM_UO(FA, 6); SCHED_FENCE();
             FA[0] = RD_QK(0, 0); FA[1] = RD_QK(0, 1); FA[2] = RD_QK(1, 0); FA[3] = RD_QK(1, 1); SCHED_FENCE();
             MM_UO(FB, 7); SCHED_FENCE();
@@ -992,12 +1023,6 @@
             bf16x8 Ub[4];
 #pragma unroll
             for (int k = 0; k < 4; ++k) Ub[k] = pack_acc(U[k >> 1], k & 1);
-            if (n + 1 < NCHUNK) {
-                const unsigned char* wv = P.ws + WS_GDNWV + (size_t)(ci0 + n + 1) * 16384;
-#pragma unroll
-                for (int mt = 0; mt < 2; ++mt) { const u32x4* src = (const u32x4*)(wv + (((w * 2 + mt) * 64 + lane) << 5)); wvn[mt][0] = src[0]; wvn[mt][1] = src[1]; }
-                gtn = ((const float*)(P.ws + WS_GT))[ci0 + n + 1];
-            }
             O[0] = MFMA32(FA[0], Ub[0], O[0]); O[1] = MFMA32(FA[1], Ub[0], O[1]); O[0] = MFMA32(FA[2], Ub[1], O[0]); O[1] = MFMA32(FA[3], Ub[1], O[1]); SCHED_FENCE();
             FA[0] = RD_KT(2, 0); FA[1] = RD_KT(3, 0); FA[2] = RD_KT(0, 1); FA[3] = RD_KT(1, 1); SCHED_FENCE();
             S[0] = S[0] * gt;
@@ -1294,6 +1319,20 @@
             const float z = bf2f(proj[(size_t)r * NIN + 1536 + h * 128 + e]);
             mix[(size_t)r * D + h * 128 + e] = f2bf((p ? o1 : o0) * rstd * P.in[I_GNW][e] * siluf_(z)); }
     }
+    {
+        const f32x4* ck = (const f32x4*)P.in[I_CK]; const f32x4* cv = (const f32x4*)P.in[I_CV];
+        f32x4* ok = (f32x4*)(P.out + O_SSWAK); f32x4* ov = (f32x4*)(P.out + O_SSWAV);
+        for (int pb = tid; pb < 4 * 8128; pb += 8 * 512) {
+            f32x4 tmp[8];
+#pragma unroll
+            for (int j = 0; j < 8; ++j) { const int pc = pb + 512 * j; if (pc < 4 * 8128) { const int sel = pc / 8128, w = pc - sel * 8128, smp = 2 * sb + (sel & 1);
+                tmp[j] = ((sel >> 1) ? cv : ck)[smp * 8192 + 64 + w]; } }
+            __builtin_amdgcn_sched_barrier(0);
+#pragma unroll
+            for (int j = 0; j < 8; ++j) { const int pc = pb + 512 * j; if (pc < 4 * 8128) { const int sel = pc / 8128, w = pc - sel * 8128, smp = 2 * sb + (sel & 1);
+                ((sel >> 1) ? ov : ok)[smp * 8192 + w] = tmp[j]; } }
+        }
+    }
 }
 #ifndef AT_KVREP
 #define AT_KVREP 1
@@ -1430,43 +1469,77 @@
 
 DI void attn_sample_item(const Params& P, LAS unsigned char* lds, int s) {
     int tid = threadIdx.x; asm volatile("" : "+v"(tid));
-    const int hq = tid >> 5, sub = tid & 31, kvh = hq >> 2, r = MP + s;
+    const int r = MP + s;
     const bf16_t* qkv = (const bf16_t*)(P.ws + WS_BIG);
     bf16_t* att = (bf16_t*)(P.ws + WS_MIX);
     LAS float* qs = (LAS float*)lds;
     LAS float* kn = qs + 1024;
     LAS float* vn = kn + 256;
     LAS float* pp = vn + 256;
+    LAS float* invs = pp + 16 * 132;
+    LAS float* part = invs + 64;
     __syncthreads();
-    { const unsigned w = *(const unsigned*)(qkv + (size_t)r * NQKV + hq * 64 + 2 * sub); qs[hq * 64 + 2 * sub] = bflo(w); qs[hq * 64 + 2 * sub + 1] = bfhi(w); }
+    { const int hq = tid >> 5, sub = tid & 31;
+      const unsigned w = *(const unsigned*)(qkv + (size_t)r * NQKV + hq * 64 + 2 * sub); qs[hq * 64 + 2 * sub] = bflo(w); qs[hq * 64 + 2 * sub + 1] = bfhi(w); }
     if (tid < 256) kn[tid] = bf2f(qkv[(size_t)r * NQKV + 1024 + tid]); else vn[tid - 256] = bf2f(qkv[(size_t)r * NQKV + 1280 + (tid - 256)]);
+    {
+        const int kvh = tid >> 7, j = tid & 127;
+        const f32x4* kr = (const f32x4*)(P.in[I_CK] + (size_t)s * 128 * 256 + (size_t)j * 256 + kvh * 64);
+        f32x4 kv[16];
+#pragma unroll
+        for (int c = 0; c < 16; ++c) kv[c] = kr[c];
+        __syncthreads();
+        float d4[4] = {0.f, 0.f, 0.f, 0.f};
+#pragma unroll
+        for (int c = 0; c < 16; ++c)
+#pragma unroll
+            for (int g = 0; g < 4; ++g) { const f32x4 qv = *(const LAS f32x4*)(qs + (4 * kvh + g) * 64 + 4 * c); d4[g] += (kv[c][0] * qv[0] + kv[c][1] * qv[1]) + (kv[c][2] * qv[2] + kv[c][3] * qv[3]); }
+#pragma unroll
+        for (int g = 0; g < 4; ++g) pp[(4 * kvh + g) * 132 + j] = d4[g] * 0.125f - alibi_slope(4 * kvh + g) * (float)(128 - j);
+        if (tid < 16) { float acc = 0.f;
+#pragma unroll
+            for (int c = 0; c < 64; ++c) acc += kn[(tid >> 2) * 64 + c] * qs[tid * 64 + c];
+            pp[tid * 132 + 128] = acc * 0.125f; }
+    }
     __syncthreads();
-    const float slope = alibi_slope(hq), sink = P.in[I_SINKS][hq];
-    const float* ck = P.in[I_CK] + (size_t)s * 128 * 256 + kvh * 64; const float* cv = P.in[I_CV] + (size_t)s * 128 * 256 + kvh * 64;
-    float sv[5]; float m = sink;
-#pragma unroll
-    for (int mm = 0; mm < 4; ++mm) { const int j = sub + 32 * mm; const f32x4* kr = (const f32x4*)(ck + (size_t)j * 256); float acc = 0.f;
-#pragma unroll
-        for (int c = 0; c < 16; ++c) { const f32x4 kv = kr[c]; const f32x4 qv = *(const LAS f32x4*)(qs + hq * 64 + 4 * c); acc += (kv[0] * qv[0] + kv[1] * qv[1]) + (kv[2] * qv[2] + kv[3] * qv[3]); }
-        sv[mm] = acc * 0.125f - slope * (float)(128 - j); m = fmaxf(m, sv[mm]); }
-    { float acc = 0.f;
-#pragma unroll
-        for (int c = 0; c < 64; ++c) acc += kn[kvh * 64 + c] * qs[hq * 64 + c];
-        sv[4] = acc * 0.125f; m = fmaxf(m, sv[4]); }
-#pragma unroll
-    for (int o = 1; o < 32; o <<= 1) m = fmaxf(m, __shfl_xor(m, o));
-    float sum = 0.f;
-#pragma unroll
-    for (int mm = 0; mm < 4; ++mm) { const float p = __expf(sv[mm] - m); pp[hq * 132 + sub + 32 * mm] = p; sum += p; }
-#pragma unroll
-    for (int o = 1; o < 32; o <<= 1) sum += __shfl_xor(sum, o);
-    const float pnew = __expf(sv[4] - m);
-    const float inv = 1.0f / (sum + pnew + __expf(sink - m));
+    { const int hq = tid >> 5, sub = tid & 31;
+      const float sink = P.in[I_SINKS][hq];
+      float sv[4]; float m = sink;
+#pragma unroll
+      for (int mm = 0; mm < 4; ++mm) { sv[mm] = pp[hq * 132 + sub + 32 * mm]; m = fmaxf(m, sv[mm]); }
+      const float snew = pp[hq * 132 + 128]; m = fmaxf(m, snew);
+#pragma unroll
+      for (int o = 1; o < 32; o <<= 1) m = fmaxf(m, __shfl_xor(m, o));
+      float sum = 0.f;
+#pragma unroll
+      for (int mm = 0; mm < 4; ++mm) { const float p = __expf(sv[mm] - m); pp[hq * 132 + sub + 32 * mm] = p; sum += p; }
+#pragma unroll
+      for (int o = 1; o < 32; o <<= 1) sum += __shfl_xor(sum, o);
+      const float pnew = __expf(snew - m);
+      if (sub == 0) { pp[hq * 132 + 128] = pnew; invs[hq] = __builtin_amdgcn_rcpf(sum + pnew + __expf(sink - m)); } }
     __syncthreads();
-    float o0 = pnew * vn[kvh * 64 + 2 * sub], o1 = pnew * vn[kvh * 64 + 2 * sub + 1];
-#pragma unroll 32
-    for (int j = 0; j < 128; ++j) { const float p = pp[hq * 132 + j]; const f32x2 vv = *(const f32x2*)(cv + (size_t)j * 256 + 2 * sub); o0 += p * vv[0]; o1 += p * vv[1]; }
-    *(unsigned*)(att + (size_t)r * D + hq * 64 + 2 * sub) = pk2(o0 * inv, o1 * inv);
+    { const int kvh = tid >> 7, jh = (tid >> 6) & 1, d = tid & 63;
+      const float* cvp = P.in[I_CV] + (size_t)s * 128 * 256 + (size_t)(64 * jh) * 256 + kvh * 64 + d;
+      float a4[4] = {0.f, 0.f, 0.f, 0.f};
+#pragma unroll 1
+      for (int jb = 0; jb < 64; jb += 32) {
+          float v[32];
+#pragma unroll
+          for (int i = 0; i < 32; ++i) v[i] = cvp[(size_t)(jb + i) * 256];
+          __builtin_amdgcn_sched_barrier(0);
+#pragma unroll
+          for (int i = 0; i < 32; ++i)
+#pragma unroll
+              for (int g = 0; g < 4; ++g) a4[g] += pp[(4 * kvh + g) * 132 + 64 * jh + jb + i] * v[i];
+      }
+#pragma unroll
+      for (int g = 0; g < 4; ++g) part[(jh * 16 + 4 * kvh + g) * 64 + d] = a4[g]; }
+    __syncthreads();
+    { const int hq = tid >> 5, sub = tid & 31, kvh = hq >> 2;
+      const float inv = invs[hq], pnew = pp[hq * 132 + 128];
+      const float o0 = part[hq * 64 + 2 * sub] + part[(16 + hq) * 64 + 2 * sub] + pnew * vn[kvh * 64 + 2 * sub];
+      const float o1 = part[hq * 64 + 2 * sub + 1] + part[(16 + hq) * 64 + 2 * sub + 1] + pnew * vn[kvh * 64 + 2 * sub + 1];
+      *(unsigned*)(att + (size_t)r * D + hq * 64 + 2 * sub) = pk2(o0 * inv, o1 * inv); }
     float* ok = P.out + O_SSWAK + (size_t)s * 128 * 256; float* ov = P.out + O_SSWAV + (size_t)s * 128 * 256;
     if (tid < 256) ok[127 * 256 + tid] = kn[tid]; else ov[127 * 256 + (tid - 256)] = vn[tid - 256];
 }
@@ -1577,7 +1650,7 @@
         pg8::Gemm g{MIX, Wb + W_OUTAB, MP, D, D}; pg8::StaticOrder S; S.init(MP, D, G, bx);
         pg8::EpiResidual E{XB0, XB, SS + 1 * (size_t)MPAD, rep_, lds};
         pg8::gemm_phase(lds, g, S, E);
-        pg8::TailArgs t{MIX, Wb + W_OUTAB, D, D, nullptr, 0, nullptr, XB0, XB, SS + 1 * (size_t)MPAD, 0, {(const f32x4*)P.in[I_CK], (const f32x4*)P.in[I_CV]}, {(f32x4*)(P.out + O_SSWAK), (f32x4*)(P.out + O_SSWAV)}};
+        pg8::TailArgs t{MIX, Wb + W_OUTAB, D, D, nullptr, 0, nullptr, XB0, XB, SS + 1 * (size_t)MPAD, -1, {(const f32x4*)P.in[I_CK], (const f32x4*)P.in[I_CV]}, {(f32x4*)(P.out + O_SSWAK), (f32x4*)(P.out + O_SSWAV)}};
         if (rep_ == 0) pg8::gemm_tail_res(t, G, lds);
     }
     SEAM(4);
@@ -1593,7 +1666,7 @@
         pg8::Gemm g{BIG, Wb + W_DN0, MP, D, FF}; pg8::StaticOrder S; S.init(MP, D, G, bx);
         pg8::EpiResidual E{XB, XB, SS + 2 * (size_t)MPAD, rep_, lds};
         pg8::gemm_phase(lds, g, S, E);
-        pg8::TailArgs t{BIG, Wb + W_DN0, FF, D, nullptr, 0, nullptr, XB, XB, SS + 2 * (size_t)MPAD, 1, {(const f32x4*)P.in[I_CK], (const f32x4*)P.in[I_CV]}, {(f32x4*)(P.out + O_SSWAK), (f32x4*)(P.out + O_SSWAV)}};
+        pg8::TailArgs t{BIG, Wb + W_DN0, FF, D, nullptr, 0, nullptr, XB, XB, SS + 2 * (size_t)MPAD, -1, {(const f32x4*)P.in[I_CK], (const f32x4*)P.in[I_CV]}, {(f32x4*)(P.out + O_SSWAK), (f32x4*)(P.out + O_SSWAV)}};
         if (rep_ == 0) pg8::gemm_tail_res(t, G, lds);
     }
     SEAM(6);
@@ -1631,7 +1704,7 @@
         pg8::Gemm g{MIX, Wb + W_OUTC, MP, D, D}; pg8::StaticOrder S; S.init(MP, D, G, bx);
         pg8::EpiResidual E{XB, XB, SS + 3 * (size_t)MPAD, rep_, lds};
         pg8::gemm_phase(lds, g, S, E);
-        pg8::TailArgs t{MIX, Wb + W_OUTC, D, D, nullptr, 0, nullptr, XB, XB, SS + 3 * (size_t)MPAD, 2, {(const f32x4*)P.in[I_CK], (const f32x4*)P.in[I_CV]}, {(f32x4*)(P.out + O_SSWAK), (f32x4*)(P.out + O_SSWAV)}};
+        pg8::TailArgs t{MIX, Wb + W_OUTC, D, D, nullptr, 0, nullptr, XB, XB, SS + 3 * (size_t)MPAD, -1, {(const f32x4*)P.in[I_CK], (const f32x4*)P.in[I_CV]}, {(f32x4*)(P.out + O_SSWAK), (f32x4*)(P.out + O_SSWAV)}};
         if (rep_ == 0) pg8::gemm_tail_res(t, G, lds);
     }
     SEAM(9);
@@ -1647,7 +1720,7 @@
         pg8::Gemm g{BIG, Wb + W_DN1, MP, D, FF}; pg8::StaticOrder S; S.init(MP, D, G, bx);
         if (FUSE_FINAL && G == 256) { pg8::EpiResidualFinal E{XB, P.out, P.in[I_NFIN], (unsigned long long*)(P.ws + WS_BA), lds}; pg8::gemm_phase(lds, g, S, E); }
         else { pg8::EpiResidual E{XB, XB, SS + 4 * (size_t)MPAD, 0, lds}; pg8::gemm_phase(lds, g, S, E); }
-        pg8::TailArgs t{BIG, Wb + W_DN1, FF, D, nullptr, 0, nullptr, XB, XB, SS + 4 * (size_t)MPAD, 3, {(const f32x4*)P.in[I_CK], (const f32x4*)P.in[I_CV]}, {(f32x4*)(P.out + O_SSWAK), (f32x4*)(P.out + O_SSWAV)}};
+        pg8::TailArgs t{BIG, Wb + W_DN1, FF, D, nullptr, 0, nullptr, XB, XB, SS + 4 * (size_t)MPAD, -1, {(const f32x4*)P.in[I_CK], (const f32x4*)P.in[I_CV]}, {(f32x4*)(P.out + O_SSWAK), (f32x4*)(P.out + O_SSWAV)}};
         pg8::gemm_tail_res(t, G, lds);
     }
     SEAM(11);
```

After: 1.808 ms. About the same (-0.8%).
